# Kernel optimization log

Hardware: AMD Instinct MI355X
Metric: run time of the kernel (lower is better)

Reference implementation:

```python
"""Hybrid bidirectional encoder trunk (DEPTH layers) applied to two request batches with the same weights.

Inputs:
  x_prompt (BATCH, SEQ, D_MODEL), x_sample (DEC_BATCH, DEC_SEQ, D_MODEL)
  c_prompt (BATCH, D_MODEL), c_sample (DEC_BATCH, D_MODEL)  per-sequence conditioning vectors
  per-layer weights stacked on a leading DEPTH axis.
Outputs: (y_prompt (BATCH, SEQ, D_MODEL), y_sample (DEC_BATCH, DEC_SEQ, D_MODEL)).

Each layer:
  h = RMSNorm(x) * (1 + scale1(c)) + shift1(c)
  one combined input projection h @ w_in, columns partitioned among three parallel mixers:
    A: 2-D neighbourhood attention over the (ROWS x GRID_W) token grid, learned 2-D relative bias
    B: dilated sliding-window attention, head groups (128,1),(512,4),(2048,16), groups mixed by
       their softmax denominators
    C: differential attention (two softmax maps, learned lambda, per-head RMSNorm)
  each branch projected to D_MODEL, merged by per-channel sigmoid gates from h, one output projection,
  residual added through adaLN gate1(c);
  then h2 = RMSNorm(x) * (1 + scale2(c)) + shift2(c), squared-ReLU MLP, residual through gate2(c).
"""
import math
import jax, jax.numpy as jnp
from jax import lax
import numpy as np

D_MODEL = 2048
BATCH = 8
SEQ = 4096
DEPTH = 2
DEC_BATCH = 16
DEC_SEQ = 2048

HEAD_DIM = 128
ROPE_THETA = 500000.0
ROT_FRAC_DIV = 4
Q_BLOCK = 128
EPS = 1e-6
NEG = -1e30
GRID_W = 64
WIN_ROWS = 8
WIN_COLS = 16
NA_HEADS = 4
DIL_WINDOWS = (128, 512, 2048)
DILATIONS = (1, 4, 16)
DIL_GROUPS = 3
DIL_HEADS = 2
DIL_SPAN = DIL_WINDOWS[0] // (2 * DILATIONS[0])
DIFF_HEADS = 6
DIFF_QK_DIM = 64
DIFF_V_DIM = 2 * DIFF_QK_DIM
D_FF = 4 * D_MODEL
NA_W = NA_HEADS * HEAD_DIM
DIL_W = DIL_GROUPS * DIL_HEADS * HEAD_DIM
DIL_OUT_W = DIL_HEADS * HEAD_DIM
DIFF_QK_W = DIFF_HEADS * 2 * DIFF_QK_DIM
DIFF_V_W = DIFF_HEADS * DIFF_V_DIM
IN_COLS = 3 * NA_W + 3 * DIL_W + 2 * DIFF_QK_W + DIFF_V_W


def rms_norm(x, g):
    xf = x.astype(jnp.float32)
    y = xf * lax.rsqrt(jnp.mean(xf * xf, axis=-1, keepdims=True) + EPS)
    return (y * g.astype(jnp.float32)).astype(x.dtype)


def partial_rope(x, pos):
    rot = x.shape[-1] // ROT_FRAC_DIV
    half = rot // 2
    inv = ROPE_THETA ** (-jnp.arange(half, dtype=jnp.float32) / half)
    ang = pos.astype(jnp.float32)[:, None] * inv[None, :]
    cos, sin = jnp.cos(ang), jnp.sin(ang)
    xr = x[..., :rot].astype(jnp.float32)
    x1, x2 = xr[..., :half], xr[..., half:]
    xr = jnp.concatenate([x1 * cos - x2 * sin, x2 * cos + x1 * sin], axis=-1)
    return jnp.concatenate([xr.astype(x.dtype), x[..., rot:]], axis=-1)


def neighbourhood_attention(q, k, v, rpb):
    B, H, S, dh = q.shape
    rows = S // GRID_W
    kh, kw = min(WIN_ROWS, rows), WIN_COLS
    qg = q.reshape(B, H, rows, GRID_W, dh)
    kg = k.reshape(B, H, rows, GRID_W, dh)
    vg = v.reshape(B, H, rows, GRID_W, dh)
    r_ids = jnp.arange(rows)
    c_ids = jnp.arange(GRID_W)
    row_start = jnp.clip(r_ids - kh // 2, 0, rows - kh)
    col_start = jnp.clip(c_ids - kw // 2, 0, GRID_W - kw)
    col_idx = col_start[:, None] + jnp.arange(kw)[None, :]
    dc = col_idx - c_ids[:, None]
    bias_c = rpb[:, :, dc + WIN_COLS - 1]
    scale = dh ** -0.5

    def one_row(rr):
        rs = row_start[rr]
        q_row = lax.dynamic_index_in_dim(qg, rr, axis=2, keepdims=False)
        k_band = lax.dynamic_slice_in_dim(kg, rs, kh, axis=2)
        v_band = lax.dynamic_slice_in_dim(vg, rs, kh, axis=2)
        k_sel = k_band[:, :, :, col_idx]
        v_sel = v_band[:, :, :, col_idx]
        s = jnp.einsum('bhwd,bhrwkd->bhwrk', q_row, k_sel,
                       preferred_element_type=jnp.float32) * scale
        dr = rs + jnp.arange(kh) - rr
        bias = bias_c[:, dr + WIN_ROWS - 1].transpose(0, 2, 1, 3)
        s = s + bias[None].astype(jnp.float32)
        p = jax.nn.softmax(s.reshape(B, H, GRID_W, kh * kw), axis=-1)
        p = p.reshape(B, H, GRID_W, kh, kw).astype(v.dtype)
        return jnp.einsum('bhwrk,bhrwkd->bhwd', p, v_sel)

    out = lax.map(one_row, r_ids)
    return out.transpose(1, 2, 0, 3, 4).reshape(B, H, S, dh)


def dilated_attention(q, k, v):
    B, G, Hg, S, dh = q.shape
    nblk = S // Q_BLOCK
    offs = jnp.arange(-DIL_SPAN, DIL_SPAN + 1)
    dil = jnp.array(DILATIONS, dtype=jnp.int32)
    scale = dh ** -0.5
    take_g = jax.vmap(lambda kk, ii: jnp.take(kk, ii, axis=2), in_axes=(1, 0), out_axes=1)

    def one_block(i):
        t = i * Q_BLOCK + jnp.arange(Q_BLOCK)
        idx = t[None, :, None] + dil[:, None, None] * offs[None, None, :]
        valid = (idx >= 0) & (idx < S)
        idxc = jnp.clip(idx, 0, S - 1)
        qb = lax.dynamic_slice_in_dim(q, i * Q_BLOCK, Q_BLOCK, axis=3)
        kb = take_g(k, idxc)
        vb = take_g(v, idxc)
        s = jnp.einsum('bghqd,bghqnd->bghqn', qb, kb,
                       preferred_element_type=jnp.float32) * scale
        s = jnp.where(valid[None, :, None], s, NEG)
        lse = jax.nn.logsumexp(s, axis=-1)
        p = jnp.exp(s - lse[..., None])
        o = jnp.einsum('bghqn,bghqnd->bghqd', p.astype(v.dtype), vb,
                       preferred_element_type=jnp.float32)
        alpha = jax.nn.softmax(lse, axis=1)
        return jnp.sum(alpha[..., None] * o, axis=1).astype(v.dtype)

    out = lax.map(one_block, jnp.arange(nblk))
    return out.transpose(1, 2, 0, 3, 4).reshape(B, Hg, S, dh)


def diff_attention(q, k, v, lam):
    B, H, _, S, dc = q.shape
    nblk = S // Q_BLOCK
    scale = dc ** -0.5
    qblocks = jnp.moveaxis(q.reshape(B, H, 2, nblk, Q_BLOCK, dc), 3, 0)

    def one_block(qb):
        s = jnp.einsum('bhcqd,bhckd->bhcqk', qb, k,
                       preferred_element_type=jnp.float32) * scale
        p = jax.nn.softmax(s, axis=-1)
        a = p[:, :, 0] - lam * p[:, :, 1]
        return jnp.einsum('bhqk,bhkd->bhqd', a.astype(v.dtype), v)

    out = lax.map(one_block, qblocks)
    return out.transpose(1, 2, 0, 3, 4).reshape(B, H, S, v.shape[-1])


def encoder_layer(x, c, layer_idx, norm1_g, w_ada, b_ada, w_in, qn_a, kn_a, rpb_a,
                  qn_b, kn_b, qn_c, kn_c, lam_q1, lam_k1, lam_q2, lam_k2, subln_c,
                  w_br_a, w_br_b, w_br_c, w_gate, b_gate, w_out, norm2_g, w_ff1, w_ff2):
    B, S, _ = x.shape
    pos = jnp.arange(S)
    mod = (jax.nn.silu(c) @ w_ada + b_ada).astype(x.dtype)[:, None, :]
    sh1, sc1, g1, sh2, sc2, g2 = jnp.split(mod, 6, axis=-1)

    h = rms_norm(x, norm1_g) * (1 + sc1) + sh1
    z = h @ w_in
    widths = [NA_W, NA_W, NA_W, DIL_W, DIL_W, DIL_W, DIFF_QK_W, DIFF_QK_W]
    splits = [int(s) for s in np.cumsum(widths)]
    qa, ka, va, qb, kb, vb, qc, kc, vc = jnp.split(z, splits, axis=-1)

    to_na = lambda t: t.reshape(B, S, NA_HEADS, HEAD_DIM).transpose(0, 2, 1, 3)
    oa = neighbourhood_attention(rms_norm(to_na(qa), qn_a), rms_norm(to_na(ka), kn_a),
                                 to_na(va), rpb_a)

    to_dil = lambda t: t.reshape(B, S, DIL_GROUPS, DIL_HEADS, HEAD_DIM).transpose(0, 2, 3, 1, 4)
    ob = dilated_attention(partial_rope(rms_norm(to_dil(qb), qn_b), pos),
                           partial_rope(rms_norm(to_dil(kb), kn_b), pos),
                           to_dil(vb))

    to_diff = lambda t: t.reshape(B, S, DIFF_HEADS, 2, DIFF_QK_DIM).transpose(0, 2, 3, 1, 4)
    lam_init = 0.8 - 0.6 * math.exp(-0.3 * layer_idx)
    lam = (jnp.exp(jnp.sum(lam_q1.astype(jnp.float32) * lam_k1.astype(jnp.float32)))
           - jnp.exp(jnp.sum(lam_q2.astype(jnp.float32) * lam_k2.astype(jnp.float32)))
           + lam_init)
    vcs = vc.reshape(B, S, DIFF_HEADS, DIFF_V_DIM).transpose(0, 2, 1, 3)
    oc = diff_attention(partial_rope(rms_norm(to_diff(qc), qn_c), pos),
                        partial_rope(rms_norm(to_diff(kc), kn_c), pos), vcs, lam)
    oc = rms_norm(oc, subln_c) * (1.0 - lam_init)

    ya = oa.transpose(0, 2, 1, 3).reshape(B, S, NA_W) @ w_br_a
    yb = ob.transpose(0, 2, 1, 3).reshape(B, S, DIL_OUT_W) @ w_br_b
    yc = oc.transpose(0, 2, 1, 3).reshape(B, S, DIFF_V_W) @ w_br_c
    ga, gb, gc = jnp.split(jax.nn.sigmoid(h @ w_gate + b_gate), 3, axis=-1)
    x = x + g1 * ((ga * ya + gb * yb + gc * yc) @ w_out)

    h2 = rms_norm(x, norm2_g) * (1 + sc2) + sh2
    f = jnp.square(jax.nn.relu(h2 @ w_ff1)) @ w_ff2
    return x + g2 * f


def setup_inputs(seed: int = 0) -> dict:
    key = jax.random.key(seed)
    ks = jax.random.split(key, 29)

    def nrm(i, shape, scale):
        return jax.random.normal(ks[i], shape, jnp.float32) * scale

    D = D_MODEL
    return {
        "x_prompt": nrm(0, (BATCH, SEQ, D), 1.0),
        "x_sample": nrm(1, (DEC_BATCH, DEC_SEQ, D), 1.0),
        "c_prompt": nrm(2, (BATCH, D), 1.0),
        "c_sample": nrm(3, (DEC_BATCH, D), 1.0),
        "norm1_g": 1.0 + nrm(4, (DEPTH, D), 0.05),
        "w_ada": nrm(5, (DEPTH, D, 6 * D), 0.5 * D ** -0.5),
        "b_ada": nrm(6, (DEPTH, 6 * D), 0.02),
        "w_in": nrm(7, (DEPTH, D, IN_COLS), D ** -0.5),
        "qn_a": 1.0 + nrm(8, (DEPTH, HEAD_DIM), 0.05),
        "kn_a": 1.0 + nrm(9, (DEPTH, HEAD_DIM), 0.05),
        "rpb_a": nrm(10, (DEPTH, NA_HEADS, 2 * WIN_ROWS - 1, 2 * WIN_COLS - 1), 0.5),
        "qn_b": 1.0 + nrm(11, (DEPTH, HEAD_DIM), 0.05),
        "kn_b": 1.0 + nrm(12, (DEPTH, HEAD_DIM), 0.05),
        "qn_c": 1.0 + nrm(13, (DEPTH, DIFF_QK_DIM), 0.05),
        "kn_c": 1.0 + nrm(14, (DEPTH, DIFF_QK_DIM), 0.05),
        "lam_q1": nrm(15, (DEPTH, DIFF_QK_DIM), 0.1),
        "lam_k1": nrm(16, (DEPTH, DIFF_QK_DIM), 0.1),
        "lam_q2": nrm(17, (DEPTH, DIFF_QK_DIM), 0.1),
        "lam_k2": nrm(18, (DEPTH, DIFF_QK_DIM), 0.1),
        "subln_c": 1.0 + nrm(19, (DEPTH, DIFF_V_DIM), 0.05),
        "w_br_a": nrm(20, (DEPTH, NA_W, D), NA_W ** -0.5),
        "w_br_b": nrm(21, (DEPTH, DIL_OUT_W, D), DIL_OUT_W ** -0.5),
        "w_br_c": nrm(22, (DEPTH, DIFF_V_W, D), DIFF_V_W ** -0.5),
        "w_gate": nrm(23, (DEPTH, D, 3 * D), D ** -0.5),
        "b_gate": nrm(24, (DEPTH, 3 * D), 0.02),
        "w_out": nrm(25, (DEPTH, D, D), D ** -0.5),
        "norm2_g": 1.0 + nrm(26, (DEPTH, D), 0.05),
        "w_ff1": nrm(27, (DEPTH, D, D_FF), D ** -0.5),
        "w_ff2": nrm(28, (DEPTH, D_FF, D), D_FF ** -0.5),
    }


def reference(x_prompt, x_sample, c_prompt, c_sample, norm1_g, w_ada, b_ada, w_in,
              qn_a, kn_a, rpb_a, qn_b, kn_b, qn_c, kn_c, lam_q1, lam_k1, lam_q2, lam_k2,
              subln_c, w_br_a, w_br_b, w_br_c, w_gate, b_gate, w_out, norm2_g, w_ff1, w_ff2):
    y_prompt, y_sample = x_prompt, x_sample
    for l in range(DEPTH):
        p = (norm1_g[l], w_ada[l], b_ada[l], w_in[l], qn_a[l], kn_a[l], rpb_a[l],
             qn_b[l], kn_b[l], qn_c[l], kn_c[l], lam_q1[l], lam_k1[l], lam_q2[l], lam_k2[l],
             subln_c[l], w_br_a[l], w_br_b[l], w_br_c[l], w_gate[l], b_gate[l], w_out[l],
             norm2_g[l], w_ff1[l], w_ff2[l])
        y_prompt = encoder_layer(y_prompt, c_prompt, l, *p)
        y_sample = encoder_layer(y_sample, c_sample, l, *p)
    return (y_prompt, y_sample)
```

## Files before the change

### kernel.hip

```cpp
#include <hip/hip_runtime.h>
#include <hip/hip_bf16.h>
#include <cstdio>
#include <cstdint>
#include <cmath>
namespace pg8 {
#define PG8_LAS __attribute__((address_space(3)))
typedef unsigned short bf16_t;
typedef short bf16x8 __attribute__((ext_vector_type(8)));
typedef float f32x4 __attribute__((ext_vector_type(4)));
typedef unsigned u32x4 __attribute__((ext_vector_type(4)));
constexpr int BM = 256, BK = 64, HALF = 128, HTB = HALF * BK * 2  , STAGE_BYTES = 8 * HTB, NXCD = 8, WGM = 8;

__host__ __device__ __forceinline__ int lds_byte(int r, int c) { const int st = (r >> 4) * 2 + (c >> 5), rr = r & 15, cc = c & 31, ob = rr * 64 + cc * 2; return st * 1024 + (ob ^ (((ob >> 9) & 1) << 5)); }
__host__ __device__ __forceinline__ void stage_rc(int b, int& R, int& C) { const int st = b / 1024, sb = b % 1024, swz = sb ^ (((sb >> 9) & 1) << 5); R = (st >> 1) * 16 + swz / 64; C = (st & 1) * 32 + (swz % 64) / 2; }
__host__ __device__ __forceinline__ int perm32(int rho) { const int n = rho >> 4, i = rho & 15; return 8 * (i >> 2) + 4 * n + (i & 3); }

struct Unit { int pm, pn; };
struct Gemm { const bf16_t* A; const bf16_t* Bt; int M, N, K; };

struct StaticOrder {
    int nM, nN, nwg, G, c;
    __host__ __device__ void init(int M, int N, int G_, int c_) { nM = M / BM; nN = N / BM; nwg = nM * nN; G = G_; c = c_; }
    __host__ __device__ bool next(int i, Unit& u) const {
        const long L = (long)i * G + c; if (L >= nwg) return false;
        int wgid = (int)L; { const int q = nwg / NXCD, r = nwg % NXCD, xcd = wgid % NXCD, off = wgid / NXCD; wgid = (xcd < r ? xcd * (q + 1) : r * (q + 1) + (xcd - r) * q) + off; }
        const int nig = WGM * nN, gid = wgid / nig, fm = gid * WGM, gsz = (nM - fm) < WGM ? (nM - fm) : WGM;
        u.pm = fm + ((wgid % nig) % gsz); u.pn = (wgid % nig) / gsz; return true;
    }
    __device__ __forceinline__ void a_ready(const Unit&) const {}
    __device__ __forceinline__ void done(const Unit&) const {}
};

typedef float f32x2 __attribute__((ext_vector_type(2)));
typedef __bf16 bf16x2v __attribute__((ext_vector_type(2)));
typedef unsigned u32x2 __attribute__((ext_vector_type(2)));
__device__ __forceinline__ unsigned cvt_pk_bf16(float lo, float hi) { f32x2 v = {lo, hi}; bf16x2v b = __builtin_convertvector(v, bf16x2v); return __builtin_bit_cast(unsigned, b); }
__device__ __forceinline__ float sigm(float x) { return __builtin_amdgcn_rcpf(1.0f + __expf(-x)); }

struct EpiIn {
    static constexpr bool PERM = true, AFTER_DRAIN = false;
    bf16_t* Z; bf16_t* G; const float* bgate;
    __device__ __forceinline__ void operator()(const f32x4 (&acc)[2][2][4][2], const Unit& u, int wr, int wc, int fr, int fq) const {
        const int row0 = u.pm * BM + wr * 64 + fr; const bool gate = u.pn >= 24;
        const int col0 = (gate ? u.pn - 24 : u.pn) * BM + wc * 32 + 8 * fq; bf16_t* base = gate ? G : Z;
        f32x4 bv[2][2];
#pragma unroll
        for (int bj = 0; bj < 2; ++bj)
#pragma unroll
            for (int n = 0; n < 2; ++n) bv[bj][n] = gate ? *(const f32x4*)(bgate + col0 + bj * HALF + 4 * n) : (f32x4){0.f, 0.f, 0.f, 0.f};
#pragma unroll
        for (int ai = 0; ai < 2; ++ai)
#pragma unroll
            for (int m = 0; m < 4; ++m) { bf16_t* rowp = base + (size_t)(row0 + ai * HALF + m * 16) * 6144 + col0;
#pragma unroll
                for (int bj = 0; bj < 2; ++bj) { f32x4 v0 = acc[ai][bj][m][0] + bv[bj][0], v1 = acc[ai][bj][m][1] + bv[bj][1];
                    if (gate) { v0 = (f32x4){sigm(v0[0]), sigm(v0[1]), sigm(v0[2]), sigm(v0[3])}; v1 = (f32x4){sigm(v1[0]), sigm(v1[1]), sigm(v1[2]), sigm(v1[3])}; }
                    u32x4 w; w.x = cvt_pk_bf16(v0[0], v0[1]); w.y = cvt_pk_bf16(v0[2], v0[3]); w.z = cvt_pk_bf16(v1[0], v1[1]); w.w = cvt_pk_bf16(v1[2], v1[3]);
                    *(u32x4*)(rowp + bj * HALF) = w; } }
    }
};
struct EpiRelu2 {
    static constexpr bool PERM = true, AFTER_DRAIN = false;
    bf16_t* O; int ldc;
    __device__ __forceinline__ void operator()(const f32x4 (&acc)[2][2][4][2], const Unit& u, int wr, int wc, int fr, int fq) const {
        const int row0 = u.pm * BM + wr * 64 + fr, col0 = u.pn * BM + wc * 32 + 8 * fq;
#pragma unroll
        for (int ai = 0; ai < 2; ++ai)
#pragma unroll
            for (int m = 0; m < 4; ++m) { bf16_t* rowp = O + (size_t)(row0 + ai * HALF + m * 16) * ldc + col0;
#pragma unroll
                for (int bj = 0; bj < 2; ++bj) { f32x4 v0 = acc[ai][bj][m][0], v1 = acc[ai][bj][m][1];
#pragma unroll
                    for (int e = 0; e < 4; ++e) { const float a0 = v0[e] > 0.f ? v0[e] : 0.f, a1 = v1[e] > 0.f ? v1[e] : 0.f; v0[e] = a0 * a0; v1[e] = a1 * a1; }
                    u32x4 w; w.x = cvt_pk_bf16(v0[0], v0[1]); w.y = cvt_pk_bf16(v0[2], v0[3]); w.z = cvt_pk_bf16(v1[0], v1[1]); w.w = cvt_pk_bf16(v1[2], v1[3]);
                    *(u32x4*)(rowp + bj * HALF) = w; } }
    }
};
struct EpiRes {
    static constexpr bool PERM = false, AFTER_DRAIN = false;
    const float* xin; float* xout; const float* gbase; int seq0, tshift;
    __device__ __forceinline__ void operator()(const f32x4 (&acc)[2][2][4][2], const Unit& u, int wr, int wc, int fr, int fq) const {
        const int row0 = u.pm * BM + wr * 64 + fr, col0 = u.pn * BM + wc * 32 + 4 * fq;
        const float* gp = gbase + (size_t)(seq0 + ((u.pm * BM) >> tshift)) * 12288 + col0;
        f32x4 gv[2][2];
#pragma unroll
        for (int bj = 0; bj < 2; ++bj)
#pragma unroll
            for (int n = 0; n < 2; ++n) gv[bj][n] = *(const f32x4*)(gp + bj * HALF + n * 16);
#pragma unroll
        for (int ai = 0; ai < 2; ++ai)
#pragma unroll
            for (int m = 0; m < 4; ++m) { const size_t off = (size_t)(row0 + ai * HALF + m * 16) * 2048 + col0;
#pragma unroll
                for (int bj = 0; bj < 2; ++bj)
#pragma unroll
                    for (int n = 0; n < 2; ++n) { const f32x4 xi = *(const f32x4*)(xin + off + bj * HALF + n * 16);
                        *(f32x4*)(xout + off + bj * HALF + n * 16) = xi + gv[bj][n] * acc[ai][bj][m][n]; } }
    }
};
template <int MODE> struct EpiBr {
    static constexpr bool PERM = false, AFTER_DRAIN = false;
    float* T; bf16_t* MRG; const bf16_t* Gt; int gcol0;
    __device__ __forceinline__ void operator()(const f32x4 (&acc)[2][2][4][2], const Unit& u, int wr, int wc, int fr, int fq) const {
        const int row0 = u.pm * BM + wr * 64 + fr, col0 = u.pn * BM + wc * 32 + 4 * fq;
#pragma unroll
        for (int ai = 0; ai < 2; ++ai)
#pragma unroll
            for (int m = 0; m < 4; ++m) { const size_t row = (size_t)(row0 + ai * HALF + m * 16);
#pragma unroll
                for (int bj = 0; bj < 2; ++bj)
#pragma unroll
                    for (int n = 0; n < 2; ++n) { const int col = col0 + bj * HALF + n * 16;
                        const u32x2 gw = *(const u32x2*)(Gt + row * 6144 + gcol0 + col);
                        const f32x4 g = {__uint_as_float(gw.x << 16), __uint_as_float(gw.x & 0xffff0000u), __uint_as_float(gw.y << 16), __uint_as_float(gw.y & 0xffff0000u)};
                        f32x4 v = g * acc[ai][bj][m][n];
                        if (MODE >= 1) v = v + *(const f32x4*)(T + row * 2048 + col);
                        if (MODE <= 1) *(f32x4*)(T + row * 2048 + col) = v;
                        else { u32x2 w; w.x = cvt_pk_bf16(v[0], v[1]); w.y = cvt_pk_bf16(v[2], v[3]); *(u32x2*)(MRG + row * 2048 + col) = w; } } }
    }
};

template <class Epi, class Sched, bool ALIGN_EPI = false, bool SP2 = false>
__device__ __forceinline__ void gemm_phase(PG8_LAS unsigned char* lds, const Gemm g, const Sched& S, const Epi& E) {
    int tid_ = threadIdx.x; asm volatile("" : "+v"(tid_));
    const int tid = tid_, wid = __builtin_amdgcn_readfirstlane(tid >> 6), lane = tid & 63, wr = wid >> 2, wc = wid & 3, fr = lane & 15, fq = lane >> 4;
    const int K = g.K, nt = K / BK;
    unsigned voffA[2], voffB[2];
#pragma unroll
    for (int i = 0; i < 2; ++i) { int R, C; stage_rc(tid * 16 + i * 8192, R, C); const int Rb = Epi::PERM ? ((R & ~31) + perm32(R & 31)) : R;
        voffA[i] = (unsigned)(R * K + C) * 2u; voffB[i] = (unsigned)(Rb * K + C) * 2u; }
    const size_t kstep = (size_t)(BK * 2);
    const size_t hstep = (size_t)HALF * K * 2;
    const size_t tstep = 2 * hstep;
    const unsigned ldsw = (unsigned)wid * 1024u;
    const int aoff = lds_byte(wr * 64 + fr, fq * 8), boff = lds_byte(wc * 32 + fr, fq * 8);
#define PG8_SA(b, h) (((b) * 2 + (h)) * HTB)
#define PG8_SB(b, h) ((4 + (b) * 2 + (h)) * HTB)
#define PG8_STAGE(bufoff, gbase, voff) do { _Pragma("unroll") for (int _i = 0; _i < 2; ++_i) \
        __builtin_amdgcn_global_load_lds((const unsigned*)((const char*)(gbase) + (voff)[_i]), (PG8_LAS unsigned*)(lds + (bufoff) + ldsw + _i * 8192), 16, 0, 0); } while (0)
#define PG8_LDA(dst, b, h) do { _Pragma("unroll") for (int m = 0; m < 4; ++m) _Pragma("unroll") for (int k = 0; k < 2; ++k) dst[m][k] = *(const PG8_LAS bf16x8*)(lds + PG8_SA(b, h) + aoff + m * 2048 + k * 1024); } while (0)
#define PG8_LDB(dst, b, h) do { _Pragma("unroll") for (int n = 0; n < 2; ++n) _Pragma("unroll") for (int k = 0; k < 2; ++k) dst[n][k] = *(const PG8_LAS bf16x8*)(lds + PG8_SB(b, h) + boff + n * 2048 + k * 1024); } while (0)
#define PG8_MMA(ai, bj, At, Bt) do { __builtin_amdgcn_s_setprio(1); _Pragma("unroll") for (int m = 0; m < 4; ++m) _Pragma("unroll") for (int n = 0; n < 2; ++n) _Pragma("unroll") for (int k = 0; k < 2; ++k) \
        acc[ai][bj][m][n] = __builtin_amdgcn_mfma_f32_16x16x32_bf16(Bt[n][k], At[m][k], acc[ai][bj][m][n], 0, 0, 0); __builtin_amdgcn_s_setprio(0); } while (0)
#define PG8_WAIT_V(n) asm volatile("s_waitcnt vmcnt(" #n ")" ::: "memory")
#define PG8_WAIT_L(n) asm volatile("s_waitcnt lgkmcnt(" #n ")" ::: "memory")
#define PG8_BAR __builtin_amdgcn_s_barrier()
#define PG8_SCHED __builtin_amdgcn_sched_barrier(0)
    Unit cur, nxt; int ui = 0;
    if (!S.next(0, cur)) return;
    f32x4 acc[2][2][4][2];
#pragma unroll
    for (int a = 0; a < 2; ++a)
#pragma unroll
        for (int b = 0; b < 2; ++b)
#pragma unroll
            for (int m = 0; m < 4; ++m)
#pragma unroll
                for (int n = 0; n < 2; ++n) acc[a][b][m][n] = (f32x4){0.f, 0.f, 0.f, 0.f};
    bf16x8 At[4][2], B0[2][2], B1[2][2];
    const char* cA = (const char*)g.A + (size_t)cur.pm * tstep; const char* cB = (const char*)g.Bt + (size_t)cur.pn * tstep;
    S.a_ready(cur);
    if constexpr (SP2) {
        PG8_STAGE(PG8_SB(0, 0), cB, voffB); PG8_STAGE(PG8_SB(0, 1), cB + hstep, voffB); PG8_STAGE(PG8_SA(0, 0), cA, voffA); PG8_STAGE(PG8_SA(0, 1), cA + hstep, voffA);
        if (wr == 1) PG8_BAR;
        PG8_WAIT_V(2); PG8_BAR;
        PG8_STAGE(PG8_SB(1, 0), cB + kstep, voffB); PG8_STAGE(PG8_SA(1, 0), cA + kstep, voffA); PG8_STAGE(PG8_SB(1, 1), cB + hstep + kstep, voffB);
        PG8_WAIT_V(6); PG8_BAR;
    } else {
        PG8_STAGE(PG8_SB(0, 0), cB, voffB); PG8_STAGE(PG8_SA(0, 0), cA, voffA); PG8_STAGE(PG8_SB(0, 1), cB + hstep, voffB); PG8_STAGE(PG8_SA(0, 1), cA + hstep, voffA);
        if (wr == 1) PG8_BAR;
        PG8_WAIT_V(4); PG8_BAR;
        PG8_STAGE(PG8_SB(1, 0), cB + kstep, voffB); PG8_STAGE(PG8_SA(1, 0), cA + kstep, voffA); PG8_STAGE(PG8_SB(1, 1), cB + hstep + kstep, voffB);
        PG8_WAIT_V(6); PG8_BAR;
    }
    for (;;) {
        const bool has_next = S.next(ui + 1, nxt);
        const char* nA = has_next ? (const char*)g.A + (size_t)nxt.pm * tstep : cA; const char* nB = has_next ? (const char*)g.Bt + (size_t)nxt.pn * tstep : cB;
#pragma unroll 1
        for (int t = 0; t < nt; t += 2) {
            const bool last = (t == nt - 2);
            const char* a1 = cA + (size_t)(t + 1) * kstep;
            const char* a2 = last ? nA : cA + (size_t)(t + 2) * kstep; const char* b2 = last ? nB : cB + (size_t)(t + 2) * kstep;
            const char* a3 = a2 + kstep; const char* b3 = b2 + kstep;
            if (last && has_next) S.a_ready(nxt);
            if constexpr (SP2) {
            PG8_LDB(B0, 0, 0); PG8_LDB(B1, 0, 1); PG8_SCHED; PG8_LDA(At, 0, 0); PG8_STAGE(PG8_SA(1, 1), a1 + hstep, voffA);
            PG8_WAIT_V(8); PG8_WAIT_L(0); PG8_BAR; PG8_MMA(0, 0, At, B0); PG8_MMA(0, 1, At, B1); PG8_BAR; PG8_SCHED;
            PG8_LDA(At, 0, 1); PG8_STAGE(PG8_SB(0, 0), b2, voffB); PG8_STAGE(PG8_SB(0, 1), b2 + hstep, voffB); PG8_STAGE(PG8_SA(0, 0), a2, voffA);
            PG8_WAIT_V(8); PG8_WAIT_L(0); PG8_BAR; PG8_MMA(1, 0, At, B0); PG8_MMA(1, 1, At, B1); PG8_BAR; PG8_SCHED;
            PG8_LDB(B0, 1, 0); PG8_LDB(B1, 1, 1); PG8_SCHED; PG8_LDA(At, 1, 0); PG8_STAGE(PG8_SA(0, 1), a2 + hstep, voffA);
            PG8_WAIT_V(8); PG8_WAIT_L(0); PG8_BAR; PG8_MMA(0, 0, At, B0); PG8_MMA(0, 1, At, B1); PG8_BAR; PG8_SCHED;
            PG8_LDA(At, 1, 1); PG8_STAGE(PG8_SB(1, 0), b3, voffB); PG8_STAGE(PG8_SB(1, 1), b3 + hstep, voffB); PG8_STAGE(PG8_SA(1, 0), a3, voffA);
            PG8_WAIT_V(8); PG8_WAIT_L(0); PG8_BAR; PG8_MMA(1, 0, At, B0); PG8_MMA(1, 1, At, B1); PG8_BAR; PG8_SCHED;
            } else {
            PG8_LDB(B0, 0, 0); PG8_SCHED; PG8_LDA(At, 0, 0); PG8_STAGE(PG8_SA(1, 1), a1 + hstep, voffA);
            PG8_WAIT_L(8); PG8_BAR; PG8_WAIT_L(0); PG8_MMA(0, 0, At, B0); PG8_BAR; PG8_SCHED;
            PG8_LDB(B1, 0, 1); PG8_STAGE(PG8_SB(0, 0), b2, voffB);
            PG8_BAR; PG8_WAIT_L(0); PG8_MMA(0, 1, At, B1); PG8_BAR;
            PG8_LDA(At, 0, 1); PG8_STAGE(PG8_SA(0, 0), a2, voffA);
            PG8_BAR; PG8_WAIT_L(0); PG8_MMA(1, 0, At, B0); PG8_BAR; PG8_SCHED;
            PG8_STAGE(PG8_SB(0, 1), b2 + hstep, voffB);
            PG8_WAIT_V(6); PG8_BAR; PG8_MMA(1, 1, At, B1); PG8_BAR;
            PG8_LDB(B0, 1, 0); PG8_SCHED; PG8_LDA(At, 1, 0); PG8_STAGE(PG8_SA(0, 1), a2 + hstep, voffA);
            PG8_WAIT_L(8); PG8_BAR; PG8_WAIT_L(0); PG8_MMA(0, 0, At, B0); PG8_BAR; PG8_SCHED;
            PG8_LDB(B1, 1, 1); PG8_STAGE(PG8_SB(1, 0), b3, voffB);
            PG8_BAR; PG8_WAIT_L(0); PG8_MMA(0, 1, At, B1); PG8_BAR;
            PG8_LDA(At, 1, 1); PG8_STAGE(PG8_SA(1, 0), a3, voffA);
            PG8_BAR; PG8_WAIT_L(0); PG8_MMA(1, 0, At, B0); PG8_BAR; PG8_SCHED;
            PG8_STAGE(PG8_SB(1, 1), b3 + hstep, voffB);
            PG8_WAIT_V(6); PG8_BAR; PG8_MMA(1, 1, At, B1); PG8_BAR;
            }
        }
        if constexpr (ALIGN_EPI) { if (wr == 0) PG8_BAR; }
        if constexpr (!Epi::AFTER_DRAIN) { E(acc, cur, wr, wc, fr, fq); S.done(cur); }
        if (!has_next) break;
#pragma unroll
        for (int a = 0; a < 2; ++a)
#pragma unroll
            for (int b = 0; b < 2; ++b)
#pragma unroll
                for (int m = 0; m < 4; ++m)
#pragma unroll
                    for (int n = 0; n < 2; ++n) acc[a][b][m][n] = (f32x4){0.f, 0.f, 0.f, 0.f};
        cur = nxt; cA = nA; cB = nB; ++ui;
        if constexpr (ALIGN_EPI) { if (wr == 1) PG8_BAR; }
    }
    PG8_WAIT_V(0);
    if constexpr (!ALIGN_EPI) { if (wr == 0) PG8_BAR; }
    PG8_BAR;
    if constexpr (Epi::AFTER_DRAIN) { E.fused(acc, cur, wr, wc, fr, fq, lds, wid, lane); S.done(cur); }
#undef PG8_SA
#undef PG8_SB
#undef PG8_STAGE
#undef PG8_LDA
#undef PG8_LDB
#undef PG8_MMA
#undef PG8_WAIT_V
#undef PG8_WAIT_L
#undef PG8_BAR
#undef PG8_SCHED
}
}

constexpr int NWAVES = 8;
constexpr int DM = 2048, NSEQ = 24, MTOT = 65536, DFF = 8192, INC = 6144;
#ifndef MK_CH
#define MK_CH 16384
#endif
constexpr int CH = MK_CH;
constexpr int NCHUNK = MTOT / CH;
constexpr float EPS = 1e-6f, LOG2E = 1.4426950408889634f, LN2 = 0.6931471805599453f;
constexpr float QS128 = 0.08838834764831845f * LOG2E, QS64 = 0.125f * LOG2E;
constexpr float NEGB = -1e30f;

constexpr size_t MiB = 1u << 20;
constexpr size_t WS_CTL = 0, CTL_ZERO_BYTES = 1 * MiB;
constexpr size_t WS_MOD = 1 * MiB;
constexpr size_t WS_ROPEB = 4 * MiB, WS_ROPEC = WS_ROPEB + 512 * 1024;
constexpr size_t WS_LAM = 5 * MiB;
constexpr size_t WS_MODP = 6 * MiB;
constexpr size_t WS_W = 48 * MiB, W_LAYER = 126 * MiB;
constexpr size_t WO_IG = 0, WO_BRA = 48 * MiB, WO_BRB = 50 * MiB, WO_BRC = 51 * MiB, WO_OUT = 54 * MiB, WO_FF1 = 62 * MiB, WO_FF2 = 94 * MiB;
constexpr size_t WS_ACT = 304 * MiB;
constexpr size_t CHS = (size_t)CH;
constexpr size_t A_H = WS_ACT;
constexpr size_t A_Z = A_H + CHS * 2048 * 2;
constexpr size_t A_QK = A_Z + CHS * 6144 * 2;
constexpr size_t A_VT = A_QK + CHS * 4096 * 2;
constexpr size_t A_G = A_VT + CHS * 2048 * 2;
constexpr size_t A_OA = A_G + CHS * 6144 * 2;
constexpr size_t A_OB = A_OA + CHS * 512 * 2;
constexpr size_t A_OC = A_OB + CHS * 256 * 2;
constexpr size_t WS_END = A_OC + CHS * 768 * 2;
constexpr size_t A_BTMP = A_Z;
constexpr size_t A_BLSE = A_BTMP + CHS * 768 * 2;
constexpr size_t A_CTMP = A_BLSE + CHS * 8 * 4;
static_assert(A_CTMP + CHS * 1536 * 4 <= A_QK, "attention temporaries fit in Z");
constexpr size_t A_TMPF = A_QK;
constexpr size_t A_U = A_Z;
static_assert(CHS * 8192 * 2 <= (A_VT - A_Z), "u fits in Z + QK");
constexpr int CW_BAR = 4096;
constexpr int CW_CHK = 65536;

constexpr int RING_OFF = 0, RING_BYTES = 131072;
constexpr int LDSCTL_OFF = RING_BYTES, MISC_OFF = LDSCTL_OFF + 320;
constexpr int LDS_BYTES = 147456;

#define GAS __attribute__((address_space(1)))
#define LAS __attribute__((address_space(3)))
typedef unsigned short bf16;
typedef unsigned v4u __attribute__((ext_vector_type(4)));
typedef unsigned v2u __attribute__((ext_vector_type(2)));
typedef float f32x4 __attribute__((ext_vector_type(4)));
typedef float f32x16 __attribute__((ext_vector_type(16)));
typedef short bf16x8 __attribute__((ext_vector_type(8)));
typedef GAS unsigned gu32;
#define LDS_WAIT() asm volatile("s_waitcnt lgkmcnt(0)" ::: "memory")
#define VM_WAIT() asm volatile("s_waitcnt vmcnt(0)" ::: "memory")
__device__ __forceinline__ unsigned pk2(float lo, float hi) { return pg8::cvt_pk_bf16(lo, hi); }
__device__ __forceinline__ float bflo(unsigned w) { return __uint_as_float(w << 16); }
__device__ __forceinline__ float bfhi(unsigned w) { return __uint_as_float(w & 0xffff0000u); }
__device__ __forceinline__ float bf1(bf16 b) { return __uint_as_float((unsigned)b << 16); }
__device__ __forceinline__ float wave_sum(float v) {
#pragma unroll
    for (int o = 1; o < 64; o <<= 1) v += __shfl_xor(v, o);
    return v;
}
#define XB_TMO      128
#define XB_XCNT(j)  (256  + 64 * (j))
#define XB_XSUB(j)  (1280 + 64 * (j))
#define XB_XGEN(j)  (2304 + 64 * (j))
#define XB_TOP      3328
#define XB_TOPGEN   3392
#define XCD_BAR_WORDS 3456
#define XB_SPIN_CAP (1u << 18)

__device__ __forceinline__ unsigned xb_ld(unsigned* p)              { return __hip_atomic_load(p, __ATOMIC_RELAXED, __HIP_MEMORY_SCOPE_AGENT); }
__device__ __forceinline__ unsigned xb_add(unsigned* p, unsigned v) { return __hip_atomic_fetch_add(p, v, __ATOMIC_RELAXED, __HIP_MEMORY_SCOPE_AGENT); }
__device__ __forceinline__ unsigned xb_xcc_id() { return (unsigned)__builtin_amdgcn_s_getreg((3 << 11) | 20) & 0xFu; }
#define XB_SPIN(cond, bar) do { unsigned _sp = 0; while (cond) { __builtin_amdgcn_s_sleep(1); \
    if ((++_sp & 255u) == 0u) { if (xb_ld(&(bar)[XB_TMO])) break; if (_sp > XB_SPIN_CAP) { atomicAdd(&(bar)[XB_TMO], 1u); break; } } } } while (0)

struct XcdBarrier {
    unsigned* bar; unsigned x;
    volatile LAS unsigned* st;
};

__device__ __forceinline__ XcdBarrier xcd_barrier_post(unsigned* bar, volatile LAS unsigned* st) {
    XcdBarrier b; b.bar = bar; b.x = xb_xcc_id(); b.st = st;
    if (threadIdx.x == 0) (void)xb_add(&bar[XB_XCNT(b.x)], 1u);
    return b;
}
__device__ __forceinline__ void xcd_barrier_complete(unsigned* bar, unsigned x, unsigned& nloc, unsigned& nx) {
    const unsigned G = gridDim.x * gridDim.y * gridDim.z;
    unsigned sum, cnt, mine, sp = 0u;
    for (;;) {
        sum = 0u; cnt = 0u; mine = 0u;
#pragma unroll
        for (unsigned j = 0; j < 16; ++j) { const unsigned c = xb_ld(&bar[XB_XCNT(j)]); sum += c; cnt += (c > 0u) ? 1u : 0u; mine = (j == x) ? c : mine; }
        if (sum == G) break;
        __builtin_amdgcn_s_sleep(1);
        if ((++sp & 255u) == 0u) { if (xb_ld(&bar[XB_TMO])) break; if (sp > XB_SPIN_CAP) { atomicAdd(&bar[XB_TMO], 1u); break; } }
    }
    nloc = mine > 0u ? mine : 1u; nx = cnt > 0u ? cnt : 1u;
}

__device__ __forceinline__ void xcd_barrier(const XcdBarrier& b) {
    asm volatile("s_waitcnt vmcnt(0)" ::: "memory");
    __syncthreads();
    if (threadIdx.x == 0) {
        unsigned* bar = b.bar;
        __builtin_amdgcn_s_waitcnt(0);
        unsigned nloc = b.st[0], nx = b.st[1];
        if (nloc == 0u) { xcd_barrier_complete(bar, b.x, nloc, nx); b.st[0] = nloc; b.st[1] = nx; }
        const unsigned old = xb_add(&bar[XB_XSUB(b.x)], 1u);
        const unsigned gen = old / nloc;
        if (old + 1u == (gen + 1u) * nloc) {
            __builtin_amdgcn_fence(__ATOMIC_RELEASE, "agent");
            asm volatile("s_waitcnt vmcnt(0)" ::: "memory");
            const unsigned og = xb_add(&bar[XB_TOP], 1u);
            const unsigned tg = og / nx;
            if (og + 1u == (tg + 1u) * nx) xb_add(&bar[XB_TOPGEN], 1u);
            else XB_SPIN(xb_ld(&bar[XB_TOPGEN]) == tg, bar);
            __builtin_amdgcn_fence(__ATOMIC_ACQUIRE, "agent");
            xb_add(&bar[XB_XGEN(b.x)], 1u);
            asm volatile("s_waitcnt vmcnt(0)" ::: "memory");
        } else {
            XB_SPIN(xb_ld(&bar[XB_XGEN(b.x)]) == gen, bar);
            __builtin_amdgcn_fence(__ATOMIC_ACQUIRE, "agent");
            asm volatile("s_waitcnt vmcnt(0)" ::: "memory");
        }
    }
    __syncthreads();
}

struct Args { const float* in[29]; float* out; unsigned char* ws; };
typedef const __attribute__((address_space(4))) unsigned long long* kargp_t;
struct AL {
    __device__ __forceinline__ static kargp_t kp() { kargp_t p = (kargp_t)__builtin_amdgcn_kernarg_segment_ptr(); asm volatile("" : "+s"(p)); return p; }
    __device__ __forceinline__ const float* in(int i) const { return (const float*)kp()[i]; }
    __device__ __forceinline__ float* out() const { return (float*)kp()[29]; }
    __device__ __forceinline__ unsigned char* ws() const { return (unsigned char*)kp()[30]; } };
enum { I_XP = 0, I_XS, I_CP, I_CS, I_N1G, I_WADA, I_BADA, I_WIN, I_QNA, I_KNA, I_RPB, I_QNB, I_KNB, I_QNC, I_KNC, I_LQ1, I_LK1, I_LQ2, I_LK2, I_SUBLN,
       I_WBRA, I_WBRB, I_WBRC, I_WGATE, I_BGATE, I_WOUT, I_N2G, I_WFF1, I_WFF2 };

__device__ __forceinline__ void phase_modp(const AL& a, LAS unsigned char* lds, int tid, int lane, int wave) {
    LAS float* sil = (LAS float*)lds;
    const float* wada = a.in(I_WADA); float* modp = (float*)(a.ws() + WS_MODP);
    for (int it = blockIdx.x; it < 256; it += gridDim.x) {
        const int l = it >> 7, ks = (it >> 3) & 15, cg = it & 7, k0 = ks * 128;
        for (int e = tid; e < 24 * 128; e += NWAVES * 64) { const int b = e >> 7, kk = e & 127;
            const float c = b < 8 ? a.in(I_CP)[b * 2048 + k0 + kk] : a.in(I_CS)[(b - 8) * 2048 + k0 + kk];
            sil[e] = c / (1.0f + __expf(-c)); }
        __syncthreads();
        const int n0 = cg * 1536 + wave * 192 + 3 * lane;
        float acc[24][3];
#pragma unroll
        for (int b = 0; b < 24; ++b) { acc[b][0] = 0.f; acc[b][1] = 0.f; acc[b][2] = 0.f; }
        const float* wp = wada + ((size_t)l * 2048 + k0) * 12288 + n0;
#pragma unroll 4
        for (int kk = 0; kk < 128; ++kk) {
            const float w0 = wp[(size_t)kk * 12288], w1 = wp[(size_t)kk * 12288 + 1], w2 = wp[(size_t)kk * 12288 + 2];
#pragma unroll
            for (int b = 0; b < 24; ++b) { const float s = sil[b * 128 + kk]; acc[b][0] += s * w0; acc[b][1] += s * w1; acc[b][2] += s * w2; }
        }
#pragma unroll
        for (int b = 0; b < 24; ++b) { float* o = modp + ((size_t)(ks * 2 + l) * 24 + b) * 12288 + n0; o[0] = acc[b][0]; o[1] = acc[b][1]; o[2] = acc[b][2]; }
        __syncthreads();
    }
}
__device__ __forceinline__ void p0_transpose_item(const float* W, int K, int N, bf16* WT, int row_off, LAS float* scr, int item, int lane) {
    const int nblk = N / 32, kb = item / nblk, nb = item % nblk, k0 = 64 * kb, n0 = 32 * nb;
#pragma unroll 8
    for (int i = 0; i < 32; ++i) { const int kk = 2 * i + (lane >> 5); scr[kk * 33 + (lane & 31)] = W[(size_t)(k0 + kk) * N + n0 + (lane & 31)]; }
    LDS_WAIT(); asm volatile("" ::: "memory");
    const int c = lane & 7;
#pragma unroll
    for (int j = 0; j < 4; ++j) { const int n = (lane >> 3) + 8 * j; const LAS float* s = scr + (8 * c) * 33 + n;
        v4u o; o.x = pk2(s[0 * 33], s[1 * 33]); o.y = pk2(s[2 * 33], s[3 * 33]); o.z = pk2(s[4 * 33], s[5 * 33]); o.w = pk2(s[6 * 33], s[7 * 33]);
        *(GAS v4u*)(WT + (size_t)(row_off + n0 + n) * K + k0 + 8 * c) = o; }
    LDS_WAIT(); asm volatile("" ::: "memory");
}
__device__ __forceinline__ void phase_pro2(const AL& a, LAS unsigned char* lds, int tid, int lane, int wave, int G) {
    const int gt = blockIdx.x * (NWAVES * 64) + tid, NGT = G * NWAVES * 64;
    { float* mod = (float*)(a.ws() + WS_MOD); const float* modp = (const float*)(a.ws() + WS_MODP); const float* bada = a.in(I_BADA);
      for (int i = gt; i < 2 * 24 * 12288; i += NGT) { const int l = i / (24 * 12288), n = i % 12288; float s = bada[l * 12288 + n];
#pragma unroll
          for (int ks = 0; ks < 16; ++ks) s += modp[(size_t)ks * (2 * 24 * 12288) + i];
          mod[i] = s; } }
    { float2* rb = (float2*)(a.ws() + WS_ROPEB); float2* rc = (float2*)(a.ws() + WS_ROPEC);
      for (int i = gt; i < 4096 * 24; i += NGT) { const int pos = i / 24, j = i % 24; const bool isb = j < 16; const int ii = isb ? j : j - 16; const double half = isb ? 16.0 : 8.0;
          const double inv = exp(-(double)ii / half * 13.122363377404328);
          const double rev = (double)pos * inv * 0.15915494309189535;
          const float fr = (float)(rev - floor(rev));
          const float2 v = make_float2(__builtin_amdgcn_cosf(fr), __builtin_amdgcn_sinf(fr));
          if (isb) rb[pos * 16 + ii] = v; else rc[pos * 8 + ii] = v; } }
    if (gt < 2) { const int l = gt; float s1 = 0.f, s2 = 0.f;
        for (int i = 0; i < 64; ++i) { s1 += a.in(I_LQ1)[l * 64 + i] * a.in(I_LK1)[l * 64 + i]; s2 += a.in(I_LQ2)[l * 64 + i] * a.in(I_LK2)[l * 64 + i]; }
        const float lam_init = 0.8f - 0.6f * expf(-0.3f * (float)l);
        ((float*)(a.ws() + WS_LAM))[l] = expf(s1) - expf(s2) + lam_init;
        float gq = 0.f, gk = 0.f;
        for (int i = 0; i < 64; ++i) { gq = fmaxf(gq, fabsf(a.in(I_QNC)[l * 64 + i])); gk = fmaxf(gk, fabsf(a.in(I_KNC)[l * 64 + i])); }
        ((float*)(a.ws() + WS_LAM))[2 + l] = 8.0f * LOG2E * gq * gk * 1.02f; }
    LAS float* scr = (LAS float*)(lds + RING_OFF + wave * 16384);
    const int gw = blockIdx.x * NWAVES + wave, NGW = G * NWAVES;
    constexpr int I_IN = 32 * 192, I_BA = 8 * 64, I_BB = 4 * 64, I_BC = 12 * 64, I_OU = 32 * 64, I_F1 = 32 * 256, I_F2 = 128 * 64;
    constexpr int PER_L = 2 * I_IN + I_BA + I_BB + I_BC + I_OU + I_F1 + I_F2;
    for (int it = gw; it < 2 * PER_L; it += NGW) {
        const int l = it / PER_L; int r = it % PER_L; unsigned char* wl = a.ws() + WS_W + (size_t)l * W_LAYER;
        if (r < I_IN) { p0_transpose_item(a.in(I_WIN) + (size_t)l * 2048 * 6144, 2048, 6144, (bf16*)(wl + WO_IG), 0, scr, r, lane); continue; } r -= I_IN;
        if (r < I_IN) { p0_transpose_item(a.in(I_WGATE) + (size_t)l * 2048 * 6144, 2048, 6144, (bf16*)(wl + WO_IG), 6144, scr, r, lane); continue; } r -= I_IN;
        if (r < I_BA) { p0_transpose_item(a.in(I_WBRA) + (size_t)l * 512 * 2048, 512, 2048, (bf16*)(wl + WO_BRA), 0, scr, r, lane); continue; } r -= I_BA;
        if (r < I_BB) { p0_transpose_item(a.in(I_WBRB) + (size_t)l * 256 * 2048, 256, 2048, (bf16*)(wl + WO_BRB), 0, scr, r, lane); continue; } r -= I_BB;
        if (r < I_BC) { p0_transpose_item(a.in(I_WBRC) + (size_t)l * 768 * 2048, 768, 2048, (bf16*)(wl + WO_BRC), 0, scr, r, lane); continue; } r -= I_BC;
        if (r < I_OU) { p0_transpose_item(a.in(I_WOUT) + (size_t)l * 2048 * 2048, 2048, 2048, (bf16*)(wl + WO_OUT), 0, scr, r, lane); continue; } r -= I_OU;
        if (r < I_F1) { p0_transpose_item(a.in(I_WFF1) + (size_t)l * 2048 * 8192, 2048, 8192, (bf16*)(wl + WO_FF1), 0, scr, r, lane); continue; } r -= I_F1;
        p0_transpose_item(a.in(I_WFF2) + (size_t)l * 8192 * 2048, 8192, 2048, (bf16*)(wl + WO_FF2), 0, scr, r, lane);
    }
}

__device__ __forceinline__ void phase_norm(const float* xsrc, const float* gn, const float* modl, int sh_off, int sc_off, int seq0, int tshift, bf16* H, int gw, int NGW, int lane) {
    for (int blk = gw; blk < CH / 8; blk += NGW) {
        const int r0 = blk * 8; const float* mo = modl + (size_t)(seq0 + (r0 >> tshift)) * 12288;
        f32x4 A[8], B[8];
#pragma unroll
        for (int j = 0; j < 8; ++j) { const int c = 4 * lane + 256 * j; const f32x4 g = *(const f32x4*)(gn + c), sc = *(const f32x4*)(mo + sc_off + c); A[j] = g * (1.0f + sc); B[j] = *(const f32x4*)(mo + sh_off + c); }
        for (int r = 0; r < 8; ++r) {
            const f32x4* xr = (const f32x4*)(xsrc + (size_t)(r0 + r) * 2048) + lane; f32x4 v[8]; float s = 0.f;
#pragma unroll
            for (int j = 0; j < 8; ++j) { v[j] = xr[64 * j]; s += (v[j].x * v[j].x + v[j].y * v[j].y) + (v[j].z * v[j].z + v[j].w * v[j].w); }
            const float rstd = rsqrtf(wave_sum(s) * (1.0f / 2048.0f) + EPS);
            v2u* o8 = (v2u*)(H + (size_t)(r0 + r) * 2048) + lane;
#pragma unroll
            for (int j = 0; j < 8; ++j) { const f32x4 o = v[j] * rstd * A[j] + B[j]; v2u w; w.x = pk2(o.x, o.y); w.y = pk2(o.z, o.w); o8[64 * j] = w; }
        }
    }
}
__device__ __forceinline__ int perm_tok(int p, int dsh, int Lsh) { return dsh == 0 ? p : (((p & ((1 << Lsh) - 1)) << dsh) + (p >> Lsh)); }
__device__ __forceinline__ void prep_qk_item(const bf16* Z, bf16* QK, const AL& a, int l, int item, int S, int tshift, int lane) {
    const int slot = item & 31, rb = item >> 5;
    int srccol, dstcol, dsh = 0, kind = 0; const float* gain; float scale = 1.f;
    if (slot < 4) { srccol = 128 * slot; dstcol = 128 * slot; gain = a.in(I_QNA) + l * 128; scale = QS128; }
    else if (slot < 8) { const int j = slot - 4; srccol = 512 + 128 * j; dstcol = 512 + 128 * j; gain = a.in(I_KNA) + l * 128; }
    else if (slot < 14) { const int j = slot - 8; srccol = 1536 + 128 * j; dstcol = 1024 + 128 * j; kind = 1; gain = a.in(I_QNB) + l * 128; scale = QS128; dsh = 2 * (j >> 1); }
    else if (slot < 20) { const int j = slot - 14; srccol = 2304 + 128 * j; dstcol = 1792 + 128 * j; kind = 1; gain = a.in(I_KNB) + l * 128; dsh = 2 * (j >> 1); }
    else if (slot < 26) { const int j = slot - 20; srccol = 3840 + 128 * j; dstcol = 2560 + 128 * j; kind = 2; gain = a.in(I_QNC) + l * 64; scale = QS64; }
    else { const int j = slot - 26; srccol = 4608 + 128 * j; dstcol = 3328 + 128 * j; kind = 2; gain = a.in(I_KNC) + l * 64; }
    const int sub = lane & 15, Lsh = tshift - dsh;
    float g[8];
#pragma unroll
    for (int e = 0; e < 8; ++e) g[e] = gain[((8 * sub) & (kind == 2 ? 63 : 127)) + e];
    const float2* ropeB = (const float2*)(a.ws() + WS_ROPEB); const float2* ropeC = (const float2*)(a.ws() + WS_ROPEC);
    for (int pass = 0; pass < 16; ++pass) {
        const int orow = rb * 64 + pass * 4 + (lane >> 4), sl = orow >> tshift, p = orow & (S - 1);
        const int t = perm_tok(p, dsh, Lsh);
        const v4u w = *(const v4u*)(Z + (size_t)((sl << tshift) + t) * 6144 + srccol + 8 * sub);
        float y[8] = {bflo(w.x), bfhi(w.x), bflo(w.y), bfhi(w.y), bflo(w.z), bfhi(w.z), bflo(w.w), bfhi(w.w)};
        float ss = 0.f;
#pragma unroll
        for (int e = 0; e < 8; ++e) ss += y[e] * y[e];
        ss += __shfl_xor(ss, 1); ss += __shfl_xor(ss, 2); ss += __shfl_xor(ss, 4);
        if (kind != 2) ss += __shfl_xor(ss, 8);
        const float rstd = rsqrtf(ss * (kind == 2 ? (1.0f / 64.0f) : (1.0f / 128.0f)) + EPS);
#pragma unroll
        for (int e = 0; e < 8; ++e) y[e] = y[e] * rstd * g[e];
        if (kind != 0) {
            const int RS = kind == 1 ? 2 : 1, subg = kind == 1 ? sub : (sub & 7);
            float pr[8];
#pragma unroll
            for (int e = 0; e < 8; ++e) pr[e] = __shfl_xor(y[e], RS);
            if (subg < 2 * RS) { const bool first = subg < RS; const int ib = 8 * (subg & (RS - 1));
                const float2* tab = kind == 1 ? ropeB + t * 16 + ib : ropeC + t * 8 + ib;
#pragma unroll
                for (int e = 0; e < 8; ++e) { const float2 cs = tab[e]; y[e] = first ? y[e] * cs.x - pr[e] * cs.y : y[e] * cs.x + pr[e] * cs.y; } }
        }
        v4u o; o.x = pk2(y[0] * scale, y[1] * scale); o.y = pk2(y[2] * scale, y[3] * scale); o.z = pk2(y[4] * scale, y[5] * scale); o.w = pk2(y[6] * scale, y[7] * scale);
        *(v4u*)(QK + (size_t)orow * 4096 + dstcol + 8 * sub) = o;
    }
}
__device__ __forceinline__ void prep_vt_item(const bf16* Z, bf16* VT, int item, int S, int tshift, LAS unsigned short* T, int lane) {
    const int dh = item & 1, vh = (item >> 1) & 15, pb = item >> 5;
    int srccol, dsh = 0;
    if (vh < 4) srccol = 1024 + 128 * vh; else if (vh < 10) { const int j = vh - 4; srccol = 3072 + 128 * j; dsh = 2 * (j >> 1); } else srccol = 5376 + 128 * (vh - 10);
    srccol += 64 * dh;
    const int o0 = pb * 64, sl = o0 >> tshift, p0 = o0 & (S - 1), Lsh = tshift - dsh;
#pragma unroll
    for (int pass = 0; pass < 8; ++pass) { const int i = pass * 8 + (lane >> 3), c8 = lane & 7, t = perm_tok(p0 + i, dsh, Lsh);
        const v4u w = *(const v4u*)(Z + (size_t)((sl << tshift) + t) * 6144 + srccol + 8 * c8);
        LAS unsigned short* tp = T + (8 * c8) * 68 + i;
        tp[0 * 68] = (unsigned short)(w.x & 0xffffu); tp[1 * 68] = (unsigned short)(w.x >> 16); tp[2 * 68] = (unsigned short)(w.y & 0xffffu); tp[3 * 68] = (unsigned short)(w.y >> 16);
        tp[4 * 68] = (unsigned short)(w.z & 0xffffu); tp[5 * 68] = (unsigned short)(w.z >> 16); tp[6 * 68] = (unsigned short)(w.w & 0xffffu); tp[7 * 68] = (unsigned short)(w.w >> 16); }
    LDS_WAIT(); asm volatile("" ::: "memory");
#pragma unroll
    for (int pass = 0; pass < 16; ++pass) { const int d = pass * 4 + (lane >> 4), c4 = lane & 15;
        const v2u v = *(const LAS v2u*)(T + d * 68 + 4 * c4);
        *(v2u*)(VT + (size_t)((sl * 16 + vh) * 128 + 64 * dh + d) * S + p0 + 4 * c4) = v; }
    LDS_WAIT(); asm volatile("" ::: "memory");
}
__device__ __forceinline__ void phase_prep(const AL& a, int l, LAS unsigned char* lds, int S, int tshift, int gw, int NGW, int wave, int lane) {
    const bf16* Z = (const bf16*)(a.ws() + A_Z); bf16* QK = (bf16*)(a.ws() + A_QK); bf16* VT = (bf16*)(a.ws() + A_VT);
    for (int it = gw; it < (CH / 64) * 32; it += NGW) prep_qk_item(Z, QK, a, l, it, S, tshift, lane);
    LAS unsigned short* T = (LAS unsigned short*)(lds + RING_OFF + wave * 16384);
    for (int it = gw; it < (CH / 64) * 32; it += NGW) prep_vt_item(Z, VT, it, S, tshift, T, lane);
}

namespace att {
#define MFMA32(a, b, c) __builtin_amdgcn_mfma_f32_32x32x16_bf16((a), (b), (c), 0, 0, 0)
__device__ __forceinline__ float ex2(float x) { return __builtin_amdgcn_exp2f(x); }
struct MaskNone { static constexpr bool MASKED = false; __device__ __forceinline__ float operator()(float v, int) const { return v; } };
struct MaskB { static constexpr bool MASKED = true; int dq;
    __device__ __forceinline__ float operator()(float v, int koff) const { const int d = dq + koff; return (d >= -64 && d <= 64) ? v : NEGB; } };
struct MaskA { static constexpr bool MASKED = true; const LAS float* brow; int kc0, qc, cs;
    __device__ __forceinline__ float operator()(float v, int koff) const { const int kc = kc0 + koff; int di = kc - qc + 15; di = di < 0 ? 0 : (di > 30 ? 30 : di);
        const float b = brow[di]; return (kc >= cs && kc < cs + 16) ? v + b : NEGB; } };

template <int NK, class MaskFn>
__device__ __forceinline__ void tile_step(const bf16* Kt, const bf16* VTt, int S, const bf16x8 (&qf)[NK], f32x16 (&o)[4], float& m, float& l, int lane, const MaskFn& mf) {
    const int r32 = lane & 31, hi = lane >> 5;
    const int pim = (r32 & 19) | ((r32 & 4) << 1) | ((r32 & 8) >> 1);
    const bf16* kp = Kt + (size_t)pim * 4096 + 8 * hi;
    bf16x8 kf[NK];
#pragma unroll
    for (int d0 = 0; d0 < NK; ++d0) kf[d0] = *(const bf16x8*)(kp + 16 * d0);
    bf16x8 vf[4][2];
    const bf16* vp = VTt + (size_t)r32 * S + 8 * hi;
#pragma unroll
    for (int db = 0; db < 4; ++db)
#pragma unroll
        for (int s2 = 0; s2 < 2; ++s2) vf[db][s2] = *(const bf16x8*)(vp + (size_t)(32 * db) * S + 16 * s2);
    f32x16 s;
#pragma unroll
    for (int r = 0; r < 16; ++r) s[r] = 0.f;
#pragma unroll
    for (int d0 = 0; d0 < NK; ++d0) s = MFMA32(kf[d0], qf[d0], s);
    float mx = NEGB;
#pragma unroll
    for (int r = 0; r < 16; ++r) { s[r] = mf(s[r], 16 * (r >> 3) + 8 * hi + (r & 7)); mx = fmaxf(mx, s[r]); }
    mx = fmaxf(mx, __shfl_xor(mx, 32));
    const float mn = fmaxf(m, mx), alpha = ex2(m - mn);
    float ps = 0.f;
#pragma unroll
    for (int r = 0; r < 16; ++r) { float p = ex2(s[r] - mn); if (MaskFn::MASKED) p = s[r] <= -1e29f ? 0.f : p; s[r] = p; ps += p; }
    l = l * alpha + ps; m = mn;
    if (!__all(alpha == 1.0f)) {
#pragma unroll
        for (int db = 0; db < 4; ++db)
#pragma unroll
            for (int r = 0; r < 16; ++r) o[db][r] *= alpha;
    }
    bf16x8 pf[2];
#pragma unroll
    for (int s2 = 0; s2 < 2; ++s2) { v4u w; w.x = pk2(s[8 * s2 + 0], s[8 * s2 + 1]); w.y = pk2(s[8 * s2 + 2], s[8 * s2 + 3]); w.z = pk2(s[8 * s2 + 4], s[8 * s2 + 5]); w.w = pk2(s[8 * s2 + 6], s[8 * s2 + 7]); pf[s2] = __builtin_bit_cast(bf16x8, w); }
#pragma unroll
    for (int db = 0; db < 4; ++db)
#pragma unroll
        for (int s2 = 0; s2 < 2; ++s2) o[db] = MFMA32(vf[db][s2], pf[s2], o[db]);
}
template <int NK> __device__ __forceinline__ void load_q(const bf16* Qp, bf16x8 (&qf)[NK], int lane) {
    const bf16* q = Qp + (size_t)(lane & 31) * 4096 + 8 * (lane >> 5);
#pragma unroll
    for (int d0 = 0; d0 < NK; ++d0) qf[d0] = *(const bf16x8*)(q + 16 * d0);
}
__device__ __forceinline__ void zero_o(f32x16 (&o)[4]) {
#pragma unroll
    for (int db = 0; db < 4; ++db)
#pragma unroll
        for (int r = 0; r < 16; ++r) o[db][r] = 0.f;
}
__device__ __forceinline__ void store_o_bf16(bf16* dst, const f32x16 (&o)[4], float inv, int hi) {
#pragma unroll
    for (int db = 0; db < 4; ++db)
#pragma unroll
        for (int g = 0; g < 4; ++g) { v2u w; w.x = pk2(o[db][4 * g] * inv, o[db][4 * g + 1] * inv); w.y = pk2(o[db][4 * g + 2] * inv, o[db][4 * g + 3] * inv);
            *(v2u*)(dst + 32 * db + 8 * g + 4 * hi) = w; }
}
__device__ __forceinline__ void store_o_f32(float* dst, const f32x16 (&o)[4], float inv, int hi) {
#pragma unroll
    for (int db = 0; db < 4; ++db)
#pragma unroll
        for (int g = 0; g < 4; ++g) { const f32x4 v = {o[db][4 * g] * inv, o[db][4 * g + 1] * inv, o[db][4 * g + 2] * inv, o[db][4 * g + 3] * inv};
            *(f32x4*)(dst + 32 * db + 8 * g + 4 * hi) = v; }
}
__device__ __forceinline__ void wave_c(const bf16* QK, const bf16* VT, float* CTMP, int sl, int map, int q0, int S, int tshift, int lane) {
    const size_t row0 = (size_t)sl << tshift; const int hi = lane >> 5;
    const bf16* Kp = QK + row0 * 4096 + 3328 + 64 * map;
    const bf16* Vp = VT + (size_t)((sl * 16 + 10 + (map >> 1)) * 128) * S;
    bf16x8 qf[4]; load_q<4>(QK + (row0 + q0) * 4096 + 2560 + 64 * map, qf, lane);
    f32x16 o[4]; zero_o(o); float m = NEGB, l = 0.f; const MaskNone mf;
    for (int kb = 0; kb < S; kb += 32) tile_step<4, MaskNone>(Kp + (size_t)kb * 4096, Vp + kb, S, qf, o, m, l, lane, mf);
    l += __shfl_xor(l, 32);
    store_o_f32(CTMP + (row0 + q0 + (lane & 31)) * 1536 + map * 128, o, 1.0f / l, hi);
}
__device__ __forceinline__ void wave_b(const bf16* QK, const bf16* VT, bf16* BTMP, float* BLSE, int sl, int slot, int p0, int S, int tshift, int lane) {
    const size_t row0 = (size_t)sl << tshift; const int hi = lane >> 5, dsh = 2 * (slot >> 1), Lsh = tshift - dsh;
    const bf16* Kp = QK + row0 * 4096 + 1792 + 128 * slot;
    const bf16* Vp = VT + (size_t)((sl * 16 + 4 + slot) * 128) * S;
    bf16x8 qf[8]; load_q<8>(QK + (row0 + p0) * 4096 + 1024 + 128 * slot, qf, lane);
    f32x16 o[4]; zero_o(o); float m = NEGB, l = 0.f;
    const int qp = p0 + (lane & 31);
#pragma unroll 1
    for (int ti = 0; ti < 5; ++ti) { const int kb = p0 - 64 + 32 * ti;
        if (kb < 0 || kb >= S || (kb >> Lsh) != (p0 >> Lsh)) continue;
        const MaskB mf{kb - qp};
        tile_step<8, MaskB>(Kp + (size_t)kb * 4096, Vp + kb, S, qf, o, m, l, lane, mf); }
    l += __shfl_xor(l, 32);
    const int t = perm_tok(qp, dsh, Lsh);
    store_o_bf16(BTMP + (row0 + t) * 768 + slot * 128, o, 1.0f / l, hi);
    if (hi == 0) BLSE[(row0 + t) * 8 + slot] = (__log2f(l) + m) * LN2;
}
__device__ __forceinline__ void wave_a(const bf16* QK, const bf16* VT, bf16* OA, const LAS float* btab, int sl, int h, int r, int qh, int S, int tshift, int lane) {
    const size_t row0 = (size_t)sl << tshift; const int hi = lane >> 5, rows = S >> 6;
    int rs = r - 4; rs = rs < 0 ? 0 : (rs > rows - 8 ? rows - 8 : rs);
    const bf16* Kp = QK + row0 * 4096 + 512 + 128 * h;
    const bf16* Vp = VT + (size_t)((sl * 16 + h) * 128) * S;
    const int q0 = r * 64 + 32 * qh, qc = 32 * qh + (lane & 31);
    int cs = qc - 8; cs = cs < 0 ? 0 : (cs > 48 ? 48 : cs);
    bf16x8 qf[8]; load_q<8>(QK + (row0 + q0) * 4096 + 128 * h, qf, lane);
    f32x16 o[4]; zero_o(o); float m = NEGB, l = 0.f;
#pragma unroll 1
    for (int ti = 0; ti < 16; ++ti) { const int j = ti >> 1, chh = ti & 1, kb = (rs + j) * 64 + 32 * chh;
        const MaskA mf{btab + (rs + j - r + 7) * 31, 32 * chh, qc, cs};
        tile_step<8, MaskA>(Kp + (size_t)kb * 4096, Vp + kb, S, qf, o, m, l, lane, mf); }
    l += __shfl_xor(l, 32);
    store_o_bf16(OA + (row0 + q0 + (lane & 31)) * 512 + h * 128, o, 1.0f / l, hi);
}

constexpr int CST = 24576;
__device__ __forceinline__ void glds16(const void* gsrc, unsigned lds_dst) { unsigned keep;
    asm volatile("s_mov_b32 %0, m0\n\ts_mov_b32 m0, %2\n\ts_nop 0\n\tglobal_load_lds_dwordx4 %1, off\n\ts_mov_b32 m0, %0" : "=&s"(keep) : "v"(gsrc), "s"(lds_dst) : "memory"); }
__device__ __forceinline__ void c_dma(const bf16* Kp, const bf16* Vp, int S, int kb, unsigned sb, int wave, int lane) {
    { const int row = 8 * wave + (lane >> 3), c = (lane & 7) ^ ((row >> 1) & 7);
      glds16(Kp + (size_t)(kb + row) * 4096 + 8 * c, (unsigned)__builtin_amdgcn_readfirstlane(sb + wave * 1024)); }
#pragma unroll
    for (int jj = 0; jj < 2; ++jj) { const int j = wave + 8 * jj, row = 8 * j + (lane >> 3), c = (lane & 7) ^ ((row >> 1) & 7);
      glds16(Vp + (size_t)row * S + kb + 8 * c, (unsigned)__builtin_amdgcn_readfirstlane(sb + 8192 + j * 1024)); }
}
#define C_WAIT_BAR(N) asm volatile("s_waitcnt vmcnt(" #N ")\n\ts_barrier" ::: "memory")
__device__ __forceinline__ void unit_c_fast(const bf16* QK, const bf16* VT, float* CTMP, LAS unsigned char* ring, int sl, int map, int qb, int S, int tshift, int wave, int lane) {
    const size_t row0 = (size_t)sl << tshift; const int r32 = lane & 31, hi = lane >> 5, q0 = qb * 256 + 32 * wave;
    const bf16* Kp = QK + row0 * 4096 + 3328 + 64 * map;
    const bf16* Vp = VT + (size_t)((sl * 16 + 10 + (map >> 1)) * 128) * S;
    bf16x8 qf[4]; load_q<4>(QK + (row0 + q0) * 4096 + 2560 + 64 * map, qf, lane);
    const int pim = (r32 & 19) | ((r32 & 4) << 1) | ((r32 & 8) >> 1);
    int ka[4], va[4];
#pragma unroll
    for (int d0 = 0; d0 < 4; ++d0) ka[d0] = pim * 128 + (((2 * d0 + hi) ^ ((pim >> 1) & 7)) << 4);
#pragma unroll
    for (int x = 0; x < 4; ++x) va[x] = 8192 + r32 * 128 + (((2 * x + hi) ^ ((r32 >> 1) & 7)) << 4);
    f32x16 o[4]; zero_o(o); float l = 0.f;
    const int NT = S >> 6;
#pragma unroll
    for (int d0 = 0; d0 < 4; ++d0) asm volatile("" : "+v"(qf[d0]));
    asm volatile("s_waitcnt vmcnt(0)\n\ts_barrier" ::: "memory");
    const unsigned ring_a = (unsigned)(size_t)ring;
    c_dma(Kp, Vp, S, 0, ring_a, wave, lane); c_dma(Kp, Vp, S, 64, ring_a + CST, wave, lane);
    int st_cur = 0, st_nxt2 = 2 * CST;
#pragma unroll 1
    for (int t = 0; t < NT; ++t) {
        if (t + 1 < NT) C_WAIT_BAR(3); else C_WAIT_BAR(0);
        if (t + 2 < NT) c_dma(Kp, Vp, S, (t + 2) * 64, ring_a + st_nxt2, wave, lane);
        const LAS unsigned char* sb = ring + st_cur;
#pragma unroll
        for (int st = 0; st < 2; ++st) {
            bf16x8 kf[4];
#pragma unroll
            for (int d0 = 0; d0 < 4; ++d0) kf[d0] = *(const LAS bf16x8*)(sb + st * 4096 + ka[d0]);
            f32x16 s;
#pragma unroll
            for (int r = 0; r < 16; ++r) s[r] = 0.f;
#pragma unroll
            for (int d0 = 0; d0 < 4; ++d0) s = MFMA32(kf[d0], qf[d0], s);
            bf16x8 vf[4][2];
#pragma unroll
            for (int db = 0; db < 4; ++db)
#pragma unroll
                for (int s2 = 0; s2 < 2; ++s2) vf[db][s2] = *(const LAS bf16x8*)(sb + db * 4096 + va[2 * st + s2]);
#pragma unroll
            for (int r = 0; r < 16; ++r) { s[r] = ex2(s[r]); l += s[r]; }
            bf16x8 pf[2];
#pragma unroll
            for (int s2 = 0; s2 < 2; ++s2) { v4u w; w.x = pk2(s[8 * s2 + 0], s[8 * s2 + 1]); w.y = pk2(s[8 * s2 + 2], s[8 * s2 + 3]); w.z = pk2(s[8 * s2 + 4], s[8 * s2 + 5]); w.w = pk2(s[8 * s2 + 6], s[8 * s2 + 7]); pf[s2] = __builtin_bit_cast(bf16x8, w); }
#pragma unroll
            for (int db = 0; db < 4; ++db)
#pragma unroll
                for (int s2 = 0; s2 < 2; ++s2) o[db] = MFMA32(vf[db][s2], pf[s2], o[db]);
        }
        st_cur = st_cur == 2 * CST ? 0 : st_cur + CST; st_nxt2 = st_nxt2 == 2 * CST ? 0 : st_nxt2 + CST;
    }
    l += __shfl_xor(l, 32);
    store_o_f32(CTMP + (row0 + q0 + r32) * 1536 + map * 128, o, 1.0f / l, hi);
}
}

__device__ __forceinline__ void phase_attn(const AL& a, int l, LAS unsigned char* lds, int S, int tshift, int tid, int wave, int lane) {
    const bf16* QK = (const bf16*)(a.ws() + A_QK); const bf16* VT = (const bf16*)(a.ws() + A_VT);
    const int nqb = S >> 8, nseq = CH >> tshift;
    { float* CTMP = (float*)(a.ws() + A_CTMP); const float cbound = ((const float*)(a.ws() + WS_LAM))[2 + l];
      const int G = gridDim.x, vid = (G % 8 == 0) ? (blockIdx.x % 8) * (G / 8) + blockIdx.x / 8 : blockIdx.x;
      if (cbound <= 64.0f) {
          for (int u = vid; u < nseq * 12 * nqb; u += G) { const int qb = u % nqb, map = (u / nqb) % 12, sl = u / (nqb * 12);
              att::unit_c_fast(QK, VT, CTMP, lds + RING_OFF, sl, map, qb, S, tshift, wave, lane); }
      } else {
          for (int u = vid; u < nseq * 12 * nqb; u += G) { const int qb = u % nqb, map = (u / nqb) % 12, sl = u / (nqb * 12);
              att::wave_c(QK, VT, CTMP, sl, map, qb * 256 + 32 * wave, S, tshift, lane); } } }
    { bf16* OA = (bf16*)(a.ws() + A_OA); LAS float* btab = (LAS float*)(lds + RING_OFF);
      for (int u = blockIdx.x; u < nseq * 4 * nqb; u += gridDim.x) { const int qb = u % nqb, h = (u / nqb) % 4, sl = u / (nqb * 4);
          __syncthreads();
          for (int e = tid; e < 15 * 31; e += NWAVES * 64) btab[e] = a.in(I_RPB)[((size_t)(l * 4 + h) * 15) * 31 + e] * LOG2E;
          __syncthreads();
          att::wave_a(QK, VT, OA, btab, sl, h, 4 * qb + (wave >> 1), wave & 1, S, tshift, lane); } }
    { bf16* BTMP = (bf16*)(a.ws() + A_BTMP); float* BLSE = (float*)(a.ws() + A_BLSE);
      for (int u = blockIdx.x; u < nseq * 6 * nqb; u += gridDim.x) { const int pb = u % nqb, slot = (u / nqb) % 6, sl = u / (nqb * 6);
          att::wave_b(QK, VT, BTMP, BLSE, sl, slot, pb * 256 + 32 * wave, S, tshift, lane); } }
}
__device__ __forceinline__ void phase_combine(const AL& a, int l, int gw, int NGW, int lane) {
    const bf16* BTMP = (const bf16*)(a.ws() + A_BTMP); const float* BLSE = (const float*)(a.ws() + A_BLSE); const float* CTMP = (const float*)(a.ws() + A_CTMP);
    bf16* OB = (bf16*)(a.ws() + A_OB); bf16* OC = (bf16*)(a.ws() + A_OC);
    const float lam = ((const float*)(a.ws() + WS_LAM))[l], lam_init = 0.8f - 0.6f * expf(-0.3f * (float)l);
    const float* subln = a.in(I_SUBLN) + l * 128;
    const int sub = lane & 15, d0 = 8 * sub;
    for (int it = gw; it < (CH / 4) * 8; it += NGW) { const int slot = it & 7; const size_t row = (size_t)(it >> 3) * 4 + (lane >> 4);
        if (slot < 2) { const int hg = slot;
            const float l0 = BLSE[row * 8 + hg], l1 = BLSE[row * 8 + 2 + hg], l2 = BLSE[row * 8 + 4 + hg];
            const float mx = fmaxf(l0, fmaxf(l1, l2)); float w0 = __expf(l0 - mx), w1 = __expf(l1 - mx), w2 = __expf(l2 - mx);
            const float inv = 1.0f / (w0 + w1 + w2); w0 *= inv; w1 *= inv; w2 *= inv;
            const v4u a0 = *(const v4u*)(BTMP + row * 768 + (0 + hg) * 128 + d0), a1 = *(const v4u*)(BTMP + row * 768 + (2 + hg) * 128 + d0), a2 = *(const v4u*)(BTMP + row * 768 + (4 + hg) * 128 + d0);
            v4u o;
            o.x = pk2(w0 * bflo(a0.x) + w1 * bflo(a1.x) + w2 * bflo(a2.x), w0 * bfhi(a0.x) + w1 * bfhi(a1.x) + w2 * bfhi(a2.x));
            o.y = pk2(w0 * bflo(a0.y) + w1 * bflo(a1.y) + w2 * bflo(a2.y), w0 * bfhi(a0.y) + w1 * bfhi(a1.y) + w2 * bfhi(a2.y));
            o.z = pk2(w0 * bflo(a0.z) + w1 * bflo(a1.z) + w2 * bflo(a2.z), w0 * bfhi(a0.z) + w1 * bfhi(a1.z) + w2 * bfhi(a2.z));
            o.w = pk2(w0 * bflo(a0.w) + w1 * bflo(a1.w) + w2 * bflo(a2.w), w0 * bfhi(a0.w) + w1 * bfhi(a1.w) + w2 * bfhi(a2.w));
            *(v4u*)(OB + row * 256 + hg * 128 + d0) = o;
        } else { const int h = slot - 2;
            const float* p1 = CTMP + row * 1536 + (2 * h) * 128 + d0; const float* p2 = p1 + 128;
            const f32x4 x0 = *(const f32x4*)p1 - lam * *(const f32x4*)p2, x1 = *(const f32x4*)(p1 + 4) - lam * *(const f32x4*)(p2 + 4);
            float ss = (x0.x * x0.x + x0.y * x0.y) + (x0.z * x0.z + x0.w * x0.w) + (x1.x * x1.x + x1.y * x1.y) + (x1.z * x1.z + x1.w * x1.w);
            ss += __shfl_xor(ss, 1); ss += __shfl_xor(ss, 2); ss += __shfl_xor(ss, 4); ss += __shfl_xor(ss, 8);
            const float rstd = rsqrtf(ss * (1.0f / 128.0f) + EPS) * (1.0f - lam_init);
            const f32x4 g0 = *(const f32x4*)(subln + d0), g1 = *(const f32x4*)(subln + d0 + 4);
            v4u o; o.x = pk2(x0.x * rstd * g0.x, x0.y * rstd * g0.y); o.y = pk2(x0.z * rstd * g0.z, x0.w * rstd * g0.w);
            o.z = pk2(x1.x * rstd * g1.x, x1.y * rstd * g1.y); o.w = pk2(x1.z * rstd * g1.z, x1.w * rstd * g1.w);
            *(v4u*)(OC + row * 768 + h * 128 + d0) = o;
        }
    }
}
#define CHECK_HOOK(stage, c, l) do {} while (0)
#define CHECK_FINAL() do {} while (0)

#ifndef PHMASK
#define PHMASK 0xFFFF
#endif
#define PH(k) ((PHMASK >> (k)) & 1)
#ifndef DUPMASK
#define DUPMASK 0
#endif
#define DUP(k) ((DUPMASK >> (k)) & 1)
#ifndef BARX
#define BARX 1
#endif
__global__ void __launch_bounds__(NWAVES * 64, 2) fwd(Args kargs) {
    extern __shared__ __attribute__((aligned(16))) unsigned char lds_raw[];
    LAS unsigned char* lds = (LAS unsigned char*)lds_raw;
    volatile LAS unsigned* MISC = (volatile LAS unsigned*)(lds + MISC_OFF);
    int tid = threadIdx.x, lane = tid & 63, wave = __builtin_amdgcn_readfirstlane(tid >> 6);
    for (int u = tid; u < (LDS_BYTES - LDSCTL_OFF) / 4; u += NWAVES * 64) ((LAS unsigned*)(lds + LDSCTL_OFF))[u] = 0u;
    __syncthreads();
    const AL a{};
    XcdBarrier bar = xcd_barrier_post((unsigned*)(a.ws() + WS_CTL) + CW_BAR, MISC + 8);
#define GRID_BAR() do { for (int b_ = 0; b_ < BARX; ++b_) xcd_barrier(bar); } while (0)
    int G = gridDim.x, bid = (int)blockIdx.x;
#define LAUNDER() do { asm volatile("" : "+s"(G), "+s"(bid)); tid = threadIdx.x; asm volatile("" : "+v"(tid)); lane = tid & 63; wave = __builtin_amdgcn_readfirstlane(tid >> 6); } while (0)
#define GW (bid * NWAVES + wave)
#define NGW_ (G * NWAVES)

    if (PH(0)) phase_modp(a, lds, tid, lane, wave);
    if (DUP(0)) { __syncthreads(); phase_modp(a, lds, tid, lane, wave); }
    GRID_BAR();
    if (PH(1)) phase_pro2(a, lds, tid, lane, wave, G);
    if (DUP(1)) { __syncthreads(); phase_pro2(a, lds, tid, lane, wave, G); }
    GRID_BAR();
    CHECK_HOOK(0, 0, 0);

#pragma unroll 1
    for (int cl = 0; cl < NCHUNK * 2; ++cl) {
        int c = cl >> 1, l = cl & 1;
        asm volatile("" : "+s"(c), "+s"(l));
#define R0 (c * CH)
#define PROMPT (R0 < 32768)
#define S_ (PROMPT ? 4096 : 2048)
#define TSH (PROMPT ? 12 : 11)
#define SEQ0 (PROMPT ? (R0 >> 12) : 8 + ((R0 - 32768) >> 11))
#define XIN0 (PROMPT ? a.in(I_XP) + (size_t)R0 * DM : a.in(I_XS) + (size_t)(R0 - 32768) * DM)
#define XO (a.out() + (size_t)R0 * DM)
#define XCUR (l == 0 ? XIN0 : (const float*)XO)
#define MODL ((const float*)(a.ws() + WS_MOD) + (size_t)l * 24 * 12288)
#define WL (a.ws() + WS_W + (size_t)l * W_LAYER)
        if (PH(2)) { LAUNDER(); phase_norm(XCUR, a.in(I_N1G) + l * DM, MODL, 0, 2048, SEQ0, TSH, (bf16*)(a.ws() + A_H), GW, NGW_, lane); }
        if (DUP(2)) { LAUNDER(); __syncthreads(); phase_norm(XCUR, a.in(I_N1G) + l * DM, MODL, 0, 2048, SEQ0, TSH, (bf16*)(a.ws() + A_H), GW, NGW_, lane); }
        GRID_BAR(); CHECK_HOOK(1, c, l);
        for (int rep_ = 0; rep_ < (PH(3) ? 1 + DUP(3) : 0); ++rep_) { LAUNDER(); unsigned char* ws = a.ws(); pg8::Gemm g{(const pg8::bf16_t*)(ws + A_H), (const pg8::bf16_t*)(WL + WO_IG), CH, 2 * INC, DM}; pg8::StaticOrder So; So.init(CH, 2 * INC, G, bid);
          pg8::EpiIn E{(pg8::bf16_t*)(ws + A_Z), (pg8::bf16_t*)(ws + A_G), a.in(I_BGATE) + l * INC};
          pg8::gemm_phase<pg8::EpiIn, pg8::StaticOrder, true, true>(lds + RING_OFF, g, So, E); }
        GRID_BAR(); CHECK_HOOK(2, c, l);
        if (PH(4)) { LAUNDER(); phase_prep(a, l, lds, S_, TSH, GW, NGW_, wave, lane); }
        if (DUP(4)) { LAUNDER(); __syncthreads(); phase_prep(a, l, lds, S_, TSH, GW, NGW_, wave, lane); }
        GRID_BAR(); CHECK_HOOK(3, c, l);
        if (PH(5)) { LAUNDER(); phase_attn(a, l, lds, S_, TSH, tid, wave, lane); }
        if (DUP(5)) { LAUNDER(); __syncthreads(); phase_attn(a, l, lds, S_, TSH, tid, wave, lane); }
        GRID_BAR(); CHECK_HOOK(4, c, l);
        if (PH(6)) { LAUNDER(); phase_combine(a, l, GW, NGW_, lane); }
        if (DUP(6)) { LAUNDER(); __syncthreads(); phase_combine(a, l, GW, NGW_, lane); }
        GRID_BAR(); CHECK_HOOK(5, c, l);
        for (int rep_ = 0; rep_ < (PH(7) ? 1 + DUP(7) : 0); ++rep_) {
          { LAUNDER(); unsigned char* ws = a.ws(); pg8::StaticOrder So; So.init(CH, DM, G, bid);
            pg8::Gemm g{(const pg8::bf16_t*)(ws + A_OA), (const pg8::bf16_t*)(WL + WO_BRA), CH, DM, 512}; pg8::EpiBr<0> E{(float*)(ws + A_TMPF), (pg8::bf16_t*)(ws + A_H), (const pg8::bf16_t*)(ws + A_G), 0};
            pg8::gemm_phase<pg8::EpiBr<0>, pg8::StaticOrder, true, true>(lds + RING_OFF, g, So, E); }
          { LAUNDER(); unsigned char* ws = a.ws(); pg8::StaticOrder So; So.init(CH, DM, G, bid);
            pg8::Gemm g{(const pg8::bf16_t*)(ws + A_OB), (const pg8::bf16_t*)(WL + WO_BRB), CH, DM, 256}; pg8::EpiBr<1> E{(float*)(ws + A_TMPF), (pg8::bf16_t*)(ws + A_H), (const pg8::bf16_t*)(ws + A_G), 2048};
            pg8::gemm_phase<pg8::EpiBr<1>, pg8::StaticOrder, true, true>(lds + RING_OFF, g, So, E); }
          { LAUNDER(); unsigned char* ws = a.ws(); pg8::StaticOrder So; So.init(CH, DM, G, bid);
            pg8::Gemm g{(const pg8::bf16_t*)(ws + A_OC), (const pg8::bf16_t*)(WL + WO_BRC), CH, DM, 768}; pg8::EpiBr<2> E{(float*)(ws + A_TMPF), (pg8::bf16_t*)(ws + A_H), (const pg8::bf16_t*)(ws + A_G), 4096};
            pg8::gemm_phase<pg8::EpiBr<2>, pg8::StaticOrder, true, true>(lds + RING_OFF, g, So, E); } }
        GRID_BAR(); CHECK_HOOK(6, c, l);
        if (PH(8)) { LAUNDER(); unsigned char* ws = a.ws(); pg8::Gemm g{(const pg8::bf16_t*)(ws + A_H), (const pg8::bf16_t*)(WL + WO_OUT), CH, DM, DM}; pg8::StaticOrder So; So.init(CH, DM, G, bid);
          if (DUP(8)) { pg8::EpiRes E0{XCUR, (float*)(ws + A_G), MODL + 2 * 2048, SEQ0, TSH}; pg8::gemm_phase<pg8::EpiRes, pg8::StaticOrder, true, true>(lds + RING_OFF, g, So, E0); }
          pg8::EpiRes E{XCUR, XO, MODL + 2 * 2048, SEQ0, TSH};
          pg8::gemm_phase<pg8::EpiRes, pg8::StaticOrder, true, true>(lds + RING_OFF, g, So, E); }
        GRID_BAR(); CHECK_HOOK(7, c, l);
        if (PH(9)) { LAUNDER(); phase_norm(XO, a.in(I_N2G) + l * DM, MODL, 3 * 2048, 4 * 2048, SEQ0, TSH, (bf16*)(a.ws() + A_H), GW, NGW_, lane); }
        if (DUP(9)) { LAUNDER(); __syncthreads(); phase_norm(XO, a.in(I_N2G) + l * DM, MODL, 3 * 2048, 4 * 2048, SEQ0, TSH, (bf16*)(a.ws() + A_H), GW, NGW_, lane); }
        GRID_BAR(); CHECK_HOOK(8, c, l);
        for (int rep_ = 0; rep_ < (PH(10) ? 1 + DUP(10) : 0); ++rep_) { LAUNDER(); unsigned char* ws = a.ws(); pg8::Gemm g{(const pg8::bf16_t*)(ws + A_H), (const pg8::bf16_t*)(WL + WO_FF1), CH, DFF, DM}; pg8::StaticOrder So; So.init(CH, DFF, G, bid);
          pg8::EpiRelu2 E{(pg8::bf16_t*)(ws + A_U), DFF};
          pg8::gemm_phase<pg8::EpiRelu2, pg8::StaticOrder, true, true>(lds + RING_OFF, g, So, E); }
        GRID_BAR(); CHECK_HOOK(9, c, l);
        if (PH(11)) { LAUNDER(); unsigned char* ws = a.ws(); pg8::Gemm g{(const pg8::bf16_t*)(ws + A_U), (const pg8::bf16_t*)(WL + WO_FF2), CH, DM, DFF}; pg8::StaticOrder So; So.init(CH, DM, G, bid);
          if (DUP(11)) { pg8::EpiRes E0{XO, (float*)(ws + A_G), MODL + 5 * 2048, SEQ0, TSH}; pg8::gemm_phase<pg8::EpiRes, pg8::StaticOrder, true, true>(lds + RING_OFF, g, So, E0); }
          pg8::EpiRes E{XO, XO, MODL + 5 * 2048, SEQ0, TSH};
          pg8::gemm_phase<pg8::EpiRes, pg8::StaticOrder, true, true>(lds + RING_OFF, g, So, E); }
        GRID_BAR(); CHECK_HOOK(10, c, l);
    }
    CHECK_FINAL();
}

extern "C" void kernel_launch(void* const* d_in, const int* in_sizes, int n_in, void* d_out, int out_size, void* d_ws, size_t ws_size, hipStream_t stream) {
    static int grid = 0;
    if (grid == 0) {
        if (n_in != 29 || out_size != MTOT * DM || ws_size < WS_END) { fprintf(stderr, "kernel_launch: unexpected shapes (n_in %d out %d ws %zu need %zu)\n", n_in, out_size, ws_size, (size_t)WS_END); grid = -1; return; }
        int dev = 0, cus = 0, per_cu = 0;
        if (hipGetDevice(&dev) != hipSuccess || hipDeviceGetAttribute(&cus, hipDeviceAttributeMultiprocessorCount, dev) != hipSuccess) { grid = -1; return; }
        if (hipFuncSetAttribute((const void*)fwd, hipFuncAttributeMaxDynamicSharedMemorySize, LDS_BYTES) != hipSuccess) { grid = -1; return; }
        if (hipOccupancyMaxActiveBlocksPerMultiprocessor(&per_cu, (const void*)fwd, NWAVES * 64, LDS_BYTES) != hipSuccess || per_cu < 1) { fprintf(stderr, "kernel_launch: occupancy query says %d\n", per_cu); }
        (void)hipGetLastError();
        grid = cus;
    }
    if (grid < 0) return;
    if (hipMemsetAsync((char*)d_ws + WS_CTL, 0, CTL_ZERO_BYTES, stream) != hipSuccess) return;
    Args a{};
    for (int i = 0; i < 29; ++i) a.in[i] = (const float*)d_in[i];
    a.out = (float*)d_out; a.ws = (unsigned char*)d_ws;
    hipLaunchKernelGGL(fwd, dim3(grid), dim3(NWAVES * 64), LDS_BYTES, stream, a);
}
```

Baseline: 21.57 ms.

## Fuse three branch projections into one K-concatenated GEMM with mid-loop gate rescaling

The three separate branch-projection GEMMs, which each wrote an fp32 temporary, become a single GEMM over a concatenated K=1536 operand. Branch outputs and transposed weights are laid out side by side, and the gate ratio is applied to the accumulator at K-tile boundaries through a new mid-loop epilogue hook. This removes two GEMM passes and the fp32 read-modify-write traffic. The change also batches loads in the RMSNorm, QK-prep and V-transpose phases for more memory-level parallelism, restructures the combine phase, and clamps the sigmoid away from zero so gate ratios cannot divide by zero. The rescale divides by gate values, which could add precision error.

Result: faster. 20.30 ms (-5.9%).

```diff
diff --git a/kernel.hip b/kernel.hip
--- a/kernel.hip
+++ b/kernel.hip
@@ -35,10 +35,10 @@
 typedef __bf16 bf16x2v __attribute__((ext_vector_type(2)));
 typedef unsigned u32x2 __attribute__((ext_vector_type(2)));
 __device__ __forceinline__ unsigned cvt_pk_bf16(float lo, float hi) { f32x2 v = {lo, hi}; bf16x2v b = __builtin_convertvector(v, bf16x2v); return __builtin_bit_cast(unsigned, b); }
-__device__ __forceinline__ float sigm(float x) { return __builtin_amdgcn_rcpf(1.0f + __expf(-x)); }
+__device__ __forceinline__ float sigm(float x) { return fmaxf(__builtin_amdgcn_rcpf(1.0f + __expf(-x)), 1e-30f); }
 
 struct EpiIn {
-    static constexpr bool PERM = true, AFTER_DRAIN = false;
+    static constexpr bool PERM = true, AFTER_DRAIN = false, HAS_MID = false; static constexpr int MID_T0 = -1, MID_T1 = -1;
     bf16_t* Z; bf16_t* G; const float* bgate;
     __device__ __forceinline__ void operator()(const f32x4 (&acc)[2][2][4][2], const Unit& u, int wr, int wc, int fr, int fq) const {
         const int row0 = u.pm * BM + wr * 64 + fr; const bool gate = u.pn >= 24;
@@ -60,7 +60,7 @@
     }
 };
 struct EpiRelu2 {
-    static constexpr bool PERM = true, AFTER_DRAIN = false;
+    static constexpr bool PERM = true, AFTER_DRAIN = false, HAS_MID = false; static constexpr int MID_T0 = -1, MID_T1 = -1;
     bf16_t* O; int ldc;
     __device__ __forceinline__ void operator()(const f32x4 (&acc)[2][2][4][2], const Unit& u, int wr, int wc, int fr, int fq) const {
         const int row0 = u.pm * BM + wr * 64 + fr, col0 = u.pn * BM + wc * 32 + 8 * fq;
@@ -77,7 +77,7 @@
     }
 };
 struct EpiRes {
-    static constexpr bool PERM = false, AFTER_DRAIN = false;
+    static constexpr bool PERM = false, AFTER_DRAIN = false, HAS_MID = false; static constexpr int MID_T0 = -1, MID_T1 = -1;
     const float* xin; float* xout; const float* gbase; int seq0, tshift;
     __device__ __forceinline__ void operator()(const f32x4 (&acc)[2][2][4][2], const Unit& u, int wr, int wc, int fr, int fq) const {
         const int row0 = u.pm * BM + wr * 64 + fr, col0 = u.pn * BM + wc * 32 + 4 * fq;
@@ -99,7 +99,7 @@
     }
 };
 template <int MODE> struct EpiBr {
-    static constexpr bool PERM = false, AFTER_DRAIN = false;
+    static constexpr bool PERM = false, AFTER_DRAIN = false, HAS_MID = false; static constexpr int MID_T0 = -1, MID_T1 = -1;
     float* T; bf16_t* MRG; const bf16_t* Gt; int gcol0;
     __device__ __forceinline__ void operator()(const f32x4 (&acc)[2][2][4][2], const Unit& u, int wr, int wc, int fr, int fq) const {
         const int row0 = u.pm * BM + wr * 64 + fr, col0 = u.pn * BM + wc * 32 + 4 * fq;
@@ -117,6 +117,41 @@
                         if (MODE >= 1) v = v + *(const f32x4*)(T + row * 2048 + col);
                         if (MODE <= 1) *(f32x4*)(T + row * 2048 + col) = v;
                         else { u32x2 w; w.x = cvt_pk_bf16(v[0], v[1]); w.y = cvt_pk_bf16(v[2], v[3]); *(u32x2*)(MRG + row * 2048 + col) = w; } } }
+    }
+};
+
+struct EpiBrM {
+    static constexpr bool PERM = false, AFTER_DRAIN = false, HAS_MID = true; static constexpr int MID_T0 = 8, MID_T1 = 12;
+    bf16_t* MRG; const bf16_t* Gt;
+    __device__ __forceinline__ static f32x4 ld4(const bf16_t* p) { const u32x2 w = *(const u32x2*)p;
+        return (f32x4){__uint_as_float(w.x << 16), __uint_as_float(w.x & 0xffff0000u), __uint_as_float(w.y << 16), __uint_as_float(w.y & 0xffff0000u)}; }
+    __device__ __forceinline__ void mid(f32x4 (&acc)[2][2][4][2], const Unit& u, int t, int wr, int wc, int fr, int fq) const {
+        int row0 = u.pm * BM + wr * 64 + fr, col0 = u.pn * BM + wc * 32 + 4 * fq; const int gprev = t == MID_T0 ? 0 : 2048;
+        asm volatile("" : "+v"(row0), "+v"(col0));
+#pragma unroll
+        for (int ai = 0; ai < 2; ++ai)
+#pragma unroll
+            for (int m = 0; m < 4; ++m) { const bf16_t* gp = Gt + (unsigned)((row0 + ai * HALF + m * 16) * 6144 + gprev + col0);
+#pragma unroll
+                for (int bj = 0; bj < 2; ++bj) {
+#pragma unroll
+                    for (int n = 0; n < 2; ++n) { const f32x4 a = ld4(gp + bj * HALF + n * 16), b = ld4(gp + 2048 + bj * HALF + n * 16);
+                        const f32x4 r = {a[0] * __builtin_amdgcn_rcpf(b[0]), a[1] * __builtin_amdgcn_rcpf(b[1]), a[2] * __builtin_amdgcn_rcpf(b[2]), a[3] * __builtin_amdgcn_rcpf(b[3])};
+                        acc[ai][bj][m][n] = acc[ai][bj][m][n] * r; }
+                    asm volatile("" ::: "memory"); } }
+    }
+    __device__ __forceinline__ void operator()(const f32x4 (&acc)[2][2][4][2], const Unit& u, int wr, int wc, int fr, int fq) const {
+        const int row0 = u.pm * BM + wr * 64 + fr, col0 = u.pn * BM + wc * 32 + 4 * fq;
+#pragma unroll
+        for (int ai = 0; ai < 2; ++ai)
+#pragma unroll
+            for (int m = 0; m < 4; ++m) { const size_t row = (size_t)(row0 + ai * HALF + m * 16);
+#pragma unroll
+                for (int bj = 0; bj < 2; ++bj)
+#pragma unroll
+                    for (int n = 0; n < 2; ++n) { const int col = col0 + bj * HALF + n * 16;
+                        const f32x4 v = ld4(Gt + row * 6144 + 4096 + col) * acc[ai][bj][m][n];
+                        u32x2 w; w.x = cvt_pk_bf16(v[0], v[1]); w.y = cvt_pk_bf16(v[2], v[3]); *(u32x2*)(MRG + row * 2048 + col) = w; } }
     }
 };
 
@@ -178,6 +213,7 @@
         const char* nA = has_next ? (const char*)g.A + (size_t)nxt.pm * tstep : cA; const char* nB = has_next ? (const char*)g.Bt + (size_t)nxt.pn * tstep : cB;
 #pragma unroll 1
         for (int t = 0; t < nt; t += 2) {
+            if constexpr (Epi::HAS_MID) { if (t == Epi::MID_T0 || t == Epi::MID_T1) E.mid(acc, cur, t, wr, wc, fr, fq); }
             const bool last = (t == nt - 2);
             const char* a1 = cA + (size_t)(t + 1) * kstep;
             const char* a2 = last ? nA : cA + (size_t)(t + 2) * kstep; const char* b2 = last ? nB : cB + (size_t)(t + 2) * kstep;
@@ -409,7 +445,8 @@
         __syncthreads();
     }
 }
-__device__ __forceinline__ void p0_transpose_item(const float* W, int K, int N, bf16* WT, int row_off, LAS float* scr, int item, int lane) {
+__device__ __forceinline__ void p0_transpose_item(const float* W, int K, int N, bf16* WT, int row_off, LAS float* scr, int item, int lane, int ldk = 0, int koff = 0) {
+    if (ldk == 0) ldk = K;
     const int nblk = N / 32, kb = item / nblk, nb = item % nblk, k0 = 64 * kb, n0 = 32 * nb;
 #pragma unroll 8
     for (int i = 0; i < 32; ++i) { const int kk = 2 * i + (lane >> 5); scr[kk * 33 + (lane & 31)] = W[(size_t)(k0 + kk) * N + n0 + (lane & 31)]; }
@@ -418,7 +455,7 @@
 #pragma unroll
     for (int j = 0; j < 4; ++j) { const int n = (lane >> 3) + 8 * j; const LAS float* s = scr + (8 * c) * 33 + n;
         v4u o; o.x = pk2(s[0 * 33], s[1 * 33]); o.y = pk2(s[2 * 33], s[3 * 33]); o.z = pk2(s[4 * 33], s[5 * 33]); o.w = pk2(s[6 * 33], s[7 * 33]);
-        *(GAS v4u*)(WT + (size_t)(row_off + n0 + n) * K + k0 + 8 * c) = o; }
+        *(GAS v4u*)(WT + (size_t)(row_off + n0 + n) * ldk + koff + k0 + 8 * c) = o; }
     LDS_WAIT(); asm volatile("" ::: "memory");
 }
 __device__ __forceinline__ void phase_pro2(const AL& a, LAS unsigned char* lds, int tid, int lane, int wave, int G) {
@@ -450,9 +487,9 @@
         const int l = it / PER_L; int r = it % PER_L; unsigned char* wl = a.ws() + WS_W + (size_t)l * W_LAYER;
         if (r < I_IN) { p0_transpose_item(a.in(I_WIN) + (size_t)l * 2048 * 6144, 2048, 6144, (bf16*)(wl + WO_IG), 0, scr, r, lane); continue; } r -= I_IN;
         if (r < I_IN) { p0_transpose_item(a.in(I_WGATE) + (size_t)l * 2048 * 6144, 2048, 6144, (bf16*)(wl + WO_IG), 6144, scr, r, lane); continue; } r -= I_IN;
-        if (r < I_BA) { p0_transpose_item(a.in(I_WBRA) + (size_t)l * 512 * 2048, 512, 2048, (bf16*)(wl + WO_BRA), 0, scr, r, lane); continue; } r -= I_BA;
-        if (r < I_BB) { p0_transpose_item(a.in(I_WBRB) + (size_t)l * 256 * 2048, 256, 2048, (bf16*)(wl + WO_BRB), 0, scr, r, lane); continue; } r -= I_BB;
-        if (r < I_BC) { p0_transpose_item(a.in(I_WBRC) + (size_t)l * 768 * 2048, 768, 2048, (bf16*)(wl + WO_BRC), 0, scr, r, lane); continue; } r -= I_BC;
+        if (r < I_BA) { p0_transpose_item(a.in(I_WBRA) + (size_t)l * 512 * 2048, 512, 2048, (bf16*)(wl + WO_BRA), 0, scr, r, lane, 1536, 0); continue; } r -= I_BA;
+        if (r < I_BB) { p0_transpose_item(a.in(I_WBRB) + (size_t)l * 256 * 2048, 256, 2048, (bf16*)(wl + WO_BRA), 0, scr, r, lane, 1536, 512); continue; } r -= I_BB;
+        if (r < I_BC) { p0_transpose_item(a.in(I_WBRC) + (size_t)l * 768 * 2048, 768, 2048, (bf16*)(wl + WO_BRA), 0, scr, r, lane, 1536, 768); continue; } r -= I_BC;
         if (r < I_OU) { p0_transpose_item(a.in(I_WOUT) + (size_t)l * 2048 * 2048, 2048, 2048, (bf16*)(wl + WO_OUT), 0, scr, r, lane); continue; } r -= I_OU;
         if (r < I_F1) { p0_transpose_item(a.in(I_WFF1) + (size_t)l * 2048 * 8192, 2048, 8192, (bf16*)(wl + WO_FF1), 0, scr, r, lane); continue; } r -= I_F1;
         p0_transpose_item(a.in(I_WFF2) + (size_t)l * 8192 * 2048, 8192, 2048, (bf16*)(wl + WO_FF2), 0, scr, r, lane);
@@ -465,14 +502,18 @@
         f32x4 A[8], B[8];
 #pragma unroll
         for (int j = 0; j < 8; ++j) { const int c = 4 * lane + 256 * j; const f32x4 g = *(const f32x4*)(gn + c), sc = *(const f32x4*)(mo + sc_off + c); A[j] = g * (1.0f + sc); B[j] = *(const f32x4*)(mo + sh_off + c); }
-        for (int r = 0; r < 8; ++r) {
-            const f32x4* xr = (const f32x4*)(xsrc + (size_t)(r0 + r) * 2048) + lane; f32x4 v[8]; float s = 0.f;
-#pragma unroll
-            for (int j = 0; j < 8; ++j) { v[j] = xr[64 * j]; s += (v[j].x * v[j].x + v[j].y * v[j].y) + (v[j].z * v[j].z + v[j].w * v[j].w); }
-            const float rstd = rsqrtf(wave_sum(s) * (1.0f / 2048.0f) + EPS);
+        for (int r = 0; r < 8; r += 2) {
+            const f32x4* xr0 = (const f32x4*)(xsrc + (size_t)(r0 + r) * 2048) + lane; const f32x4* xr1 = xr0 + 512; f32x4 v0[8], v1[8]; float s0 = 0.f, s1 = 0.f;
+#pragma unroll
+            for (int j = 0; j < 8; ++j) { v0[j] = xr0[64 * j]; v1[j] = xr1[64 * j]; }
+#pragma unroll
+            for (int j = 0; j < 8; ++j) { s0 += (v0[j].x * v0[j].x + v0[j].y * v0[j].y) + (v0[j].z * v0[j].z + v0[j].w * v0[j].w); s1 += (v1[j].x * v1[j].x + v1[j].y * v1[j].y) + (v1[j].z * v1[j].z + v1[j].w * v1[j].w); }
+            const float rstd0 = rsqrtf(wave_sum(s0) * (1.0f / 2048.0f) + EPS), rstd1 = rsqrtf(wave_sum(s1) * (1.0f / 2048.0f) + EPS);
             v2u* o8 = (v2u*)(H + (size_t)(r0 + r) * 2048) + lane;
 #pragma unroll
-            for (int j = 0; j < 8; ++j) { const f32x4 o = v[j] * rstd * A[j] + B[j]; v2u w; w.x = pk2(o.x, o.y); w.y = pk2(o.z, o.w); o8[64 * j] = w; }
+            for (int j = 0; j < 8; ++j) { const f32x4 o = v0[j] * rstd0 * A[j] + B[j]; v2u w; w.x = pk2(o.x, o.y); w.y = pk2(o.z, o.w); o8[64 * j] = w; }
+#pragma unroll
+            for (int j = 0; j < 8; ++j) { const f32x4 o = v1[j] * rstd1 * A[j] + B[j]; v2u w; w.x = pk2(o.x, o.y); w.y = pk2(o.z, o.w); o8[512 + 64 * j] = w; }
         }
     }
 }
@@ -491,57 +532,80 @@
 #pragma unroll
     for (int e = 0; e < 8; ++e) g[e] = gain[((8 * sub) & (kind == 2 ? 63 : 127)) + e];
     const float2* ropeB = (const float2*)(a.ws() + WS_ROPEB); const float2* ropeC = (const float2*)(a.ws() + WS_ROPEC);
-    for (int pass = 0; pass < 16; ++pass) {
-        const int orow = rb * 64 + pass * 4 + (lane >> 4), sl = orow >> tshift, p = orow & (S - 1);
-        const int t = perm_tok(p, dsh, Lsh);
-        const v4u w = *(const v4u*)(Z + (size_t)((sl << tshift) + t) * 6144 + srccol + 8 * sub);
-        float y[8] = {bflo(w.x), bfhi(w.x), bflo(w.y), bfhi(w.y), bflo(w.z), bfhi(w.z), bflo(w.w), bfhi(w.w)};
-        float ss = 0.f;
-#pragma unroll
-        for (int e = 0; e < 8; ++e) ss += y[e] * y[e];
-        ss += __shfl_xor(ss, 1); ss += __shfl_xor(ss, 2); ss += __shfl_xor(ss, 4);
-        if (kind != 2) ss += __shfl_xor(ss, 8);
-        const float rstd = rsqrtf(ss * (kind == 2 ? (1.0f / 64.0f) : (1.0f / 128.0f)) + EPS);
-#pragma unroll
-        for (int e = 0; e < 8; ++e) y[e] = y[e] * rstd * g[e];
-        if (kind != 0) {
-            const int RS = kind == 1 ? 2 : 1, subg = kind == 1 ? sub : (sub & 7);
-            float pr[8];
-#pragma unroll
-            for (int e = 0; e < 8; ++e) pr[e] = __shfl_xor(y[e], RS);
-            if (subg < 2 * RS) { const bool first = subg < RS; const int ib = 8 * (subg & (RS - 1));
-                const float2* tab = kind == 1 ? ropeB + t * 16 + ib : ropeC + t * 8 + ib;
-#pragma unroll
-                for (int e = 0; e < 8; ++e) { const float2 cs = tab[e]; y[e] = first ? y[e] * cs.x - pr[e] * cs.y : y[e] * cs.x + pr[e] * cs.y; } }
-        }
-        v4u o; o.x = pk2(y[0] * scale, y[1] * scale); o.y = pk2(y[2] * scale, y[3] * scale); o.z = pk2(y[4] * scale, y[5] * scale); o.w = pk2(y[6] * scale, y[7] * scale);
-        *(v4u*)(QK + (size_t)orow * 4096 + dstcol + 8 * sub) = o;
-    }
-}
-__device__ __forceinline__ void prep_vt_item(const bf16* Z, bf16* VT, int item, int S, int tshift, LAS unsigned short* T, int lane) {
-    const int dh = item & 1, vh = (item >> 1) & 15, pb = item >> 5;
-    int srccol, dsh = 0;
-    if (vh < 4) srccol = 1024 + 128 * vh; else if (vh < 10) { const int j = vh - 4; srccol = 3072 + 128 * j; dsh = 2 * (j >> 1); } else srccol = 5376 + 128 * (vh - 10);
-    srccol += 64 * dh;
-    const int o0 = pb * 64, sl = o0 >> tshift, p0 = o0 & (S - 1), Lsh = tshift - dsh;
-#pragma unroll
-    for (int pass = 0; pass < 8; ++pass) { const int i = pass * 8 + (lane >> 3), c8 = lane & 7, t = perm_tok(p0 + i, dsh, Lsh);
-        const v4u w = *(const v4u*)(Z + (size_t)((sl << tshift) + t) * 6144 + srccol + 8 * c8);
+    const int RS = kind == 1 ? 2 : 1, subg = kind == 1 ? sub : (sub & 7);
+    const bool roper = kind != 0 && subg < 2 * RS, first = subg < RS; const int ib = 8 * (subg & (RS - 1));
+    for (int p4 = 0; p4 < 16; p4 += 4) {
+        v4u w[4]; int tt[4]; float2 cs[4][8];
+#pragma unroll
+        for (int q = 0; q < 4; ++q) { const int orow = rb * 64 + (p4 + q) * 4 + (lane >> 4), sl = orow >> tshift, p = orow & (S - 1);
+            tt[q] = perm_tok(p, dsh, Lsh);
+            w[q] = *(const v4u*)(Z + (size_t)((sl << tshift) + tt[q]) * 6144 + srccol + 8 * sub); }
+        if (roper) {
+#pragma unroll
+            for (int q = 0; q < 4; ++q) { const float2* tab = kind == 1 ? ropeB + tt[q] * 16 + ib : ropeC + tt[q] * 8 + ib;
+#pragma unroll
+                for (int e = 0; e < 8; ++e) cs[q][e] = tab[e]; } }
+#pragma unroll
+        for (int q = 0; q < 4; ++q) { const int orow = rb * 64 + (p4 + q) * 4 + (lane >> 4);
+            float y[8] = {bflo(w[q].x), bfhi(w[q].x), bflo(w[q].y), bfhi(w[q].y), bflo(w[q].z), bfhi(w[q].z), bflo(w[q].w), bfhi(w[q].w)};
+            float ss = 0.f;
+#pragma unroll
+            for (int e = 0; e < 8; ++e) ss += y[e] * y[e];
+            ss += __shfl_xor(ss, 1); ss += __shfl_xor(ss, 2); ss += __shfl_xor(ss, 4);
+            if (kind != 2) ss += __shfl_xor(ss, 8);
+            const float rstd = rsqrtf(ss * (kind == 2 ? (1.0f / 64.0f) : (1.0f / 128.0f)) + EPS);
+#pragma unroll
+            for (int e = 0; e < 8; ++e) y[e] = y[e] * rstd * g[e];
+            if (kind != 0) {
+                float pr[8];
+#pragma unroll
+                for (int e = 0; e < 8; ++e) pr[e] = __shfl_xor(y[e], RS);
+                if (roper) {
+#pragma unroll
+                    for (int e = 0; e < 8; ++e) y[e] = first ? y[e] * cs[q][e].x - pr[e] * cs[q][e].y : y[e] * cs[q][e].x + pr[e] * cs[q][e].y; }
+            }
+            v4u o; o.x = pk2(y[0] * scale, y[1] * scale); o.y = pk2(y[2] * scale, y[3] * scale); o.z = pk2(y[4] * scale, y[5] * scale); o.w = pk2(y[6] * scale, y[7] * scale);
+            *(v4u*)(QK + (size_t)orow * 4096 + dstcol + 8 * sub) = o; }
+    }
+}
+struct VtItem { int srccol, dsh, sl, p0, vrow; };
+__device__ __forceinline__ VtItem vt_decode(int item, int S, int tshift) {
+    const int dh = item & 1, vh = (item >> 1) & 15, pb = item >> 5; VtItem v; v.dsh = 0;
+    if (vh < 4) v.srccol = 1024 + 128 * vh; else if (vh < 10) { const int j = vh - 4; v.srccol = 3072 + 128 * j; v.dsh = 2 * (j >> 1); } else v.srccol = 5376 + 128 * (vh - 10);
+    v.srccol += 64 * dh; const int o0 = pb * 64; v.sl = o0 >> tshift; v.p0 = o0 & (S - 1); v.vrow = (v.sl * 16 + vh) * 128 + 64 * dh; return v;
+}
+__device__ __forceinline__ void vt_load(const bf16* Z, const VtItem& v, int tshift, v4u (&w)[8], int lane) {
+    const int Lsh = tshift - v.dsh;
+#pragma unroll
+    for (int pass = 0; pass < 8; ++pass) { const int i = pass * 8 + (lane >> 3), c8 = lane & 7, t = perm_tok(v.p0 + i, v.dsh, Lsh);
+        w[pass] = *(const v4u*)(Z + (size_t)((v.sl << tshift) + t) * 6144 + v.srccol + 8 * c8); }
+}
+__device__ __forceinline__ void vt_store(bf16* VT, const VtItem& v, int S, const v4u (&w)[8], LAS unsigned short* T, int lane) {
+#pragma unroll
+    for (int pass = 0; pass < 8; ++pass) { const int i = pass * 8 + (lane >> 3), c8 = lane & 7;
         LAS unsigned short* tp = T + (8 * c8) * 68 + i;
-        tp[0 * 68] = (unsigned short)(w.x & 0xffffu); tp[1 * 68] = (unsigned short)(w.x >> 16); tp[2 * 68] = (unsigned short)(w.y & 0xffffu); tp[3 * 68] = (unsigned short)(w.y >> 16);
-        tp[4 * 68] = (unsigned short)(w.z & 0xffffu); tp[5 * 68] = (unsigned short)(w.z >> 16); tp[6 * 68] = (unsigned short)(w.w & 0xffffu); tp[7 * 68] = (unsigned short)(w.w >> 16); }
+        tp[0 * 68] = (unsigned short)(w[pass].x & 0xffffu); tp[1 * 68] = (unsigned short)(w[pass].x >> 16); tp[2 * 68] = (unsigned short)(w[pass].y & 0xffffu); tp[3 * 68] = (unsigned short)(w[pass].y >> 16);
+        tp[4 * 68] = (unsigned short)(w[pass].z & 0xffffu); tp[5 * 68] = (unsigned short)(w[pass].z >> 16); tp[6 * 68] = (unsigned short)(w[pass].w & 0xffffu); tp[7 * 68] = (unsigned short)(w[pass].w >> 16); }
     LDS_WAIT(); asm volatile("" ::: "memory");
 #pragma unroll
     for (int pass = 0; pass < 16; ++pass) { const int d = pass * 4 + (lane >> 4), c4 = lane & 15;
-        const v2u v = *(const LAS v2u*)(T + d * 68 + 4 * c4);
-        *(v2u*)(VT + (size_t)((sl * 16 + vh) * 128 + 64 * dh + d) * S + p0 + 4 * c4) = v; }
+        const v2u x = *(const LAS v2u*)(T + d * 68 + 4 * c4);
+        *(v2u*)(VT + (size_t)(v.vrow + d) * S + v.p0 + 4 * c4) = x; }
     LDS_WAIT(); asm volatile("" ::: "memory");
 }
 __device__ __forceinline__ void phase_prep(const AL& a, int l, LAS unsigned char* lds, int S, int tshift, int gw, int NGW, int wave, int lane) {
     const bf16* Z = (const bf16*)(a.ws() + A_Z); bf16* QK = (bf16*)(a.ws() + A_QK); bf16* VT = (bf16*)(a.ws() + A_VT);
     for (int it = gw; it < (CH / 64) * 32; it += NGW) prep_qk_item(Z, QK, a, l, it, S, tshift, lane);
     LAS unsigned short* T = (LAS unsigned short*)(lds + RING_OFF + wave * 16384);
-    for (int it = gw; it < (CH / 64) * 32; it += NGW) prep_vt_item(Z, VT, it, S, tshift, T, lane);
+    { int it = gw; const int NIT = (CH / 64) * 32;
+      if (it < NIT) { VtItem cur = vt_decode(it, S, tshift); v4u w[8]; vt_load(Z, cur, tshift, w, lane);
+          for (;;) { const int nx = it + NGW; const bool more = nx < NIT; VtItem nv = cur; v4u wn[8];
+              if (more) { nv = vt_decode(nx, S, tshift); vt_load(Z, nv, tshift, wn, lane); }
+              vt_store(VT, cur, S, w, T, lane);
+              if (!more) break;
+              cur = nv; it = nx;
+#pragma unroll
+              for (int i = 0; i < 8; ++i) w[i] = wn[i]; } } }
 }
 
 namespace att {
@@ -662,7 +726,7 @@
         const MaskA mf{btab + (rs + j - r + 7) * 31, 32 * chh, qc, cs};
         tile_step<8, MaskA>(Kp + (size_t)kb * 4096, Vp + kb, S, qf, o, m, l, lane, mf); }
     l += __shfl_xor(l, 32);
-    store_o_bf16(OA + (row0 + q0 + (lane & 31)) * 512 + h * 128, o, 1.0f / l, hi);
+    store_o_bf16(OA + (row0 + q0 + (lane & 31)) * 1536 + h * 128, o, 1.0f / l, hi);
 }
 
 constexpr int CST = 24576;
@@ -732,10 +796,10 @@
 }
 }
 
-__device__ __forceinline__ void phase_attn(const AL& a, int l, LAS unsigned char* lds, int S, int tshift, int tid, int wave, int lane) {
+__device__ __forceinline__ void phase_attn(const AL& a, int l, LAS unsigned char* lds, int S, int tshift, int tid, int wave, int lane, int types = 7) {
     const bf16* QK = (const bf16*)(a.ws() + A_QK); const bf16* VT = (const bf16*)(a.ws() + A_VT);
     const int nqb = S >> 8, nseq = CH >> tshift;
-    { float* CTMP = (float*)(a.ws() + A_CTMP); const float cbound = ((const float*)(a.ws() + WS_LAM))[2 + l];
+    if (types & 1) { float* CTMP = (float*)(a.ws() + A_CTMP); const float cbound = ((const float*)(a.ws() + WS_LAM))[2 + l];
       const int G = gridDim.x, vid = (G % 8 == 0) ? (blockIdx.x % 8) * (G / 8) + blockIdx.x / 8 : blockIdx.x;
       if (cbound <= 64.0f) {
           for (int u = vid; u < nseq * 12 * nqb; u += G) { const int qb = u % nqb, map = (u / nqb) % 12, sl = u / (nqb * 12);
@@ -743,22 +807,62 @@
       } else {
           for (int u = vid; u < nseq * 12 * nqb; u += G) { const int qb = u % nqb, map = (u / nqb) % 12, sl = u / (nqb * 12);
               att::wave_c(QK, VT, CTMP, sl, map, qb * 256 + 32 * wave, S, tshift, lane); } } }
-    { bf16* OA = (bf16*)(a.ws() + A_OA); LAS float* btab = (LAS float*)(lds + RING_OFF);
+    if (types & 2) { bf16* OA = (bf16*)(a.ws() + A_OA); LAS float* btab = (LAS float*)(lds + RING_OFF);
       for (int u = blockIdx.x; u < nseq * 4 * nqb; u += gridDim.x) { const int qb = u % nqb, h = (u / nqb) % 4, sl = u / (nqb * 4);
           __syncthreads();
           for (int e = tid; e < 15 * 31; e += NWAVES * 64) btab[e] = a.in(I_RPB)[((size_t)(l * 4 + h) * 15) * 31 + e] * LOG2E;
           __syncthreads();
           att::wave_a(QK, VT, OA, btab, sl, h, 4 * qb + (wave >> 1), wave & 1, S, tshift, lane); } }
-    { bf16* BTMP = (bf16*)(a.ws() + A_BTMP); float* BLSE = (float*)(a.ws() + A_BLSE);
+    if (types & 4) { bf16* BTMP = (bf16*)(a.ws() + A_BTMP); float* BLSE = (float*)(a.ws() + A_BLSE);
       for (int u = blockIdx.x; u < nseq * 6 * nqb; u += gridDim.x) { const int pb = u % nqb, slot = (u / nqb) % 6, sl = u / (nqb * 6);
           att::wave_b(QK, VT, BTMP, BLSE, sl, slot, pb * 256 + 32 * wave, S, tshift, lane); } }
 }
 __device__ __forceinline__ void phase_combine(const AL& a, int l, int gw, int NGW, int lane) {
     const bf16* BTMP = (const bf16*)(a.ws() + A_BTMP); const float* BLSE = (const float*)(a.ws() + A_BLSE); const float* CTMP = (const float*)(a.ws() + A_CTMP);
-    bf16* OB = (bf16*)(a.ws() + A_OB); bf16* OC = (bf16*)(a.ws() + A_OC);
+    bf16* OB = (bf16*)(a.ws() + A_OA) + 512; bf16* OC = (bf16*)(a.ws() + A_OA) + 768;
     const float lam = ((const float*)(a.ws() + WS_LAM))[l], lam_init = 0.8f - 0.6f * expf(-0.3f * (float)l);
     const float* subln = a.in(I_SUBLN) + l * 128;
     const int sub = lane & 15, d0 = 8 * sub;
+    const int NIT = (CH / 4) * 8;
+    if ((NGW & 7) == 0) {
+        const int slot = gw & 7;
+        if (slot < 2) { const int hg = slot;
+            for (int it = gw; it < NIT; it += 2 * NGW) { const bool two = it + NGW < NIT;
+                const size_t rowa = (size_t)(it >> 3) * 4 + (lane >> 4), rowb = two ? (size_t)((it + NGW) >> 3) * 4 + (lane >> 4) : rowa;
+                float la[3], lb[3]; v4u xa[3], xb[3];
+#pragma unroll
+                for (int g = 0; g < 3; ++g) { la[g] = BLSE[rowa * 8 + 2 * g + hg]; lb[g] = BLSE[rowb * 8 + 2 * g + hg];
+                    xa[g] = *(const v4u*)(BTMP + rowa * 768 + (2 * g + hg) * 128 + d0); xb[g] = *(const v4u*)(BTMP + rowb * 768 + (2 * g + hg) * 128 + d0); }
+#pragma unroll
+                for (int q = 0; q < 2; ++q) { if (q == 1 && !two) break;
+                    const float l0 = q ? lb[0] : la[0], l1 = q ? lb[1] : la[1], l2 = q ? lb[2] : la[2]; const v4u a0 = q ? xb[0] : xa[0], a1 = q ? xb[1] : xa[1], a2 = q ? xb[2] : xa[2];
+                    const float mx = fmaxf(l0, fmaxf(l1, l2)); float w0 = __expf(l0 - mx), w1 = __expf(l1 - mx), w2 = __expf(l2 - mx);
+                    const float inv = 1.0f / (w0 + w1 + w2); w0 *= inv; w1 *= inv; w2 *= inv;
+                    v4u o;
+                    o.x = pk2(w0 * bflo(a0.x) + w1 * bflo(a1.x) + w2 * bflo(a2.x), w0 * bfhi(a0.x) + w1 * bfhi(a1.x) + w2 * bfhi(a2.x));
+                    o.y = pk2(w0 * bflo(a0.y) + w1 * bflo(a1.y) + w2 * bflo(a2.y), w0 * bfhi(a0.y) + w1 * bfhi(a1.y) + w2 * bfhi(a2.y));
+                    o.z = pk2(w0 * bflo(a0.z) + w1 * bflo(a1.z) + w2 * bflo(a2.z), w0 * bfhi(a0.z) + w1 * bfhi(a1.z) + w2 * bfhi(a2.z));
+                    o.w = pk2(w0 * bflo(a0.w) + w1 * bflo(a1.w) + w2 * bflo(a2.w), w0 * bfhi(a0.w) + w1 * bfhi(a1.w) + w2 * bfhi(a2.w));
+                    *(v4u*)(OB + (q ? rowb : rowa) * 1536 + hg * 128 + d0) = o; } }
+        } else { const int h = slot - 2;
+            const f32x4 g0 = *(const f32x4*)(subln + d0), g1 = *(const f32x4*)(subln + d0 + 4);
+            for (int it = gw; it < NIT; it += 2 * NGW) { const bool two = it + NGW < NIT;
+                const size_t rowa = (size_t)(it >> 3) * 4 + (lane >> 4), rowb = two ? (size_t)((it + NGW) >> 3) * 4 + (lane >> 4) : rowa;
+                const float* pa = CTMP + rowa * 1536 + (2 * h) * 128 + d0; const float* pb = CTMP + rowb * 1536 + (2 * h) * 128 + d0;
+                const f32x4 a10 = *(const f32x4*)pa, a11 = *(const f32x4*)(pa + 4), a20 = *(const f32x4*)(pa + 128), a21 = *(const f32x4*)(pa + 132);
+                const f32x4 b10 = *(const f32x4*)pb, b11 = *(const f32x4*)(pb + 4), b20 = *(const f32x4*)(pb + 128), b21 = *(const f32x4*)(pb + 132);
+#pragma unroll
+                for (int q = 0; q < 2; ++q) { if (q == 1 && !two) break;
+                    const f32x4 x0 = q ? b10 - lam * b20 : a10 - lam * a20, x1 = q ? b11 - lam * b21 : a11 - lam * a21;
+                    float ss = (x0.x * x0.x + x0.y * x0.y) + (x0.z * x0.z + x0.w * x0.w) + (x1.x * x1.x + x1.y * x1.y) + (x1.z * x1.z + x1.w * x1.w);
+                    ss += __shfl_xor(ss, 1); ss += __shfl_xor(ss, 2); ss += __shfl_xor(ss, 4); ss += __shfl_xor(ss, 8);
+                    const float rstd = rsqrtf(ss * (1.0f / 128.0f) + EPS) * (1.0f - lam_init);
+                    v4u o; o.x = pk2(x0.x * rstd * g0.x, x0.y * rstd * g0.y); o.y = pk2(x0.z * rstd * g0.z, x0.w * rstd * g0.w);
+                    o.z = pk2(x1.x * rstd * g1.x, x1.y * rstd * g1.y); o.w = pk2(x1.z * rstd * g1.z, x1.w * rstd * g1.w);
+                    *(v4u*)(OC + (q ? rowb : rowa) * 1536 + h * 128 + d0) = o; } }
+        }
+        return;
+    }
     for (int it = gw; it < (CH / 4) * 8; it += NGW) { const int slot = it & 7; const size_t row = (size_t)(it >> 3) * 4 + (lane >> 4);
         if (slot < 2) { const int hg = slot;
             const float l0 = BLSE[row * 8 + hg], l1 = BLSE[row * 8 + 2 + hg], l2 = BLSE[row * 8 + 4 + hg];
@@ -770,7 +874,7 @@
             o.y = pk2(w0 * bflo(a0.y) + w1 * bflo(a1.y) + w2 * bflo(a2.y), w0 * bfhi(a0.y) + w1 * bfhi(a1.y) + w2 * bfhi(a2.y));
             o.z = pk2(w0 * bflo(a0.z) + w1 * bflo(a1.z) + w2 * bflo(a2.z), w0 * bfhi(a0.z) + w1 * bfhi(a1.z) + w2 * bfhi(a2.z));
             o.w = pk2(w0 * bflo(a0.w) + w1 * bflo(a1.w) + w2 * bflo(a2.w), w0 * bfhi(a0.w) + w1 * bfhi(a1.w) + w2 * bfhi(a2.w));
-            *(v4u*)(OB + row * 256 + hg * 128 + d0) = o;
+            *(v4u*)(OB + row * 1536 + hg * 128 + d0) = o;
         } else { const int h = slot - 2;
             const float* p1 = CTMP + row * 1536 + (2 * h) * 128 + d0; const float* p2 = p1 + 128;
             const f32x4 x0 = *(const f32x4*)p1 - lam * *(const f32x4*)p2, x1 = *(const f32x4*)(p1 + 4) - lam * *(const f32x4*)(p2 + 4);
@@ -780,7 +884,7 @@
             const f32x4 g0 = *(const f32x4*)(subln + d0), g1 = *(const f32x4*)(subln + d0 + 4);
             v4u o; o.x = pk2(x0.x * rstd * g0.x, x0.y * rstd * g0.y); o.y = pk2(x0.z * rstd * g0.z, x0.w * rstd * g0.w);
             o.z = pk2(x1.x * rstd * g1.x, x1.y * rstd * g1.y); o.w = pk2(x1.z * rstd * g1.z, x1.w * rstd * g1.w);
-            *(v4u*)(OC + row * 768 + h * 128 + d0) = o;
+            *(v4u*)(OC + row * 1536 + h * 128 + d0) = o;
         }
     }
 }
@@ -847,20 +951,14 @@
         GRID_BAR(); CHECK_HOOK(3, c, l);
         if (PH(5)) { LAUNDER(); phase_attn(a, l, lds, S_, TSH, tid, wave, lane); }
         if (DUP(5)) { LAUNDER(); __syncthreads(); phase_attn(a, l, lds, S_, TSH, tid, wave, lane); }
+        if (DUP(12) || DUP(13) || DUP(14)) { LAUNDER(); __syncthreads(); phase_attn(a, l, lds, S_, TSH, tid, wave, lane, DUP(12) | (DUP(13) << 1) | (DUP(14) << 2)); }
         GRID_BAR(); CHECK_HOOK(4, c, l);
         if (PH(6)) { LAUNDER(); phase_combine(a, l, GW, NGW_, lane); }
         if (DUP(6)) { LAUNDER(); __syncthreads(); phase_combine(a, l, GW, NGW_, lane); }
         GRID_BAR(); CHECK_HOOK(5, c, l);
-        for (int rep_ = 0; rep_ < (PH(7) ? 1 + DUP(7) : 0); ++rep_) {
-          { LAUNDER(); unsigned char* ws = a.ws(); pg8::StaticOrder So; So.init(CH, DM, G, bid);
-            pg8::Gemm g{(const pg8::bf16_t*)(ws + A_OA), (const pg8::bf16_t*)(WL + WO_BRA), CH, DM, 512}; pg8::EpiBr<0> E{(float*)(ws + A_TMPF), (pg8::bf16_t*)(ws + A_H), (const pg8::bf16_t*)(ws + A_G), 0};
-            pg8::gemm_phase<pg8::EpiBr<0>, pg8::StaticOrder, true, true>(lds + RING_OFF, g, So, E); }
-          { LAUNDER(); unsigned char* ws = a.ws(); pg8::StaticOrder So; So.init(CH, DM, G, bid);
-            pg8::Gemm g{(const pg8::bf16_t*)(ws + A_OB), (const pg8::bf16_t*)(WL + WO_BRB), CH, DM, 256}; pg8::EpiBr<1> E{(float*)(ws + A_TMPF), (pg8::bf16_t*)(ws + A_H), (const pg8::bf16_t*)(ws + A_G), 2048};
-            pg8::gemm_phase<pg8::EpiBr<1>, pg8::StaticOrder, true, true>(lds + RING_OFF, g, So, E); }
-          { LAUNDER(); unsigned char* ws = a.ws(); pg8::StaticOrder So; So.init(CH, DM, G, bid);
-            pg8::Gemm g{(const pg8::bf16_t*)(ws + A_OC), (const pg8::bf16_t*)(WL + WO_BRC), CH, DM, 768}; pg8::EpiBr<2> E{(float*)(ws + A_TMPF), (pg8::bf16_t*)(ws + A_H), (const pg8::bf16_t*)(ws + A_G), 4096};
-            pg8::gemm_phase<pg8::EpiBr<2>, pg8::StaticOrder, true, true>(lds + RING_OFF, g, So, E); } }
+        for (int rep_ = 0; rep_ < (PH(7) ? 1 + DUP(7) : 0); ++rep_) { LAUNDER(); unsigned char* ws = a.ws(); pg8::StaticOrder So; So.init(CH, DM, G, bid);
+          pg8::Gemm g{(const pg8::bf16_t*)(ws + A_OA), (const pg8::bf16_t*)(WL + WO_BRA), CH, DM, 1536}; pg8::EpiBrM E{(pg8::bf16_t*)(ws + A_H), (const pg8::bf16_t*)(ws + A_G)};
+          pg8::gemm_phase<pg8::EpiBrM, pg8::StaticOrder, true, true>(lds + RING_OFF, g, So, E); }
         GRID_BAR(); CHECK_HOOK(6, c, l);
         if (PH(8)) { LAUNDER(); unsigned char* ws = a.ws(); pg8::Gemm g{(const pg8::bf16_t*)(ws + A_H), (const pg8::bf16_t*)(WL + WO_OUT), CH, DM, DM}; pg8::StaticOrder So; So.init(CH, DM, G, bid);
           if (DUP(8)) { pg8::EpiRes E0{XCUR, (float*)(ws + A_G), MODL + 2 * 2048, SEQ0, TSH}; pg8::gemm_phase<pg8::EpiRes, pg8::StaticOrder, true, true>(lds + RING_OFF, g, So, E0); }
```
